# Performance work log

Hardware: AMD Instinct MI355X
Metric: run time of the kernel (lower is better)

## Reference

```python
"""Hybrid chunk-causal streaming-encoder trunk.

DEPTH layers, each one pre-RMSNorm mixer sub-layer with a residual add. The
normalised input goes through ONE combined input projection whose columns are
partitioned among three parallel branches:
  A) forgetting attention (FoX): softmax attention with a data-dependent
     cumulative log-forget-gate bias, per-frame causal, no rotary;
  B) Mamba-2 SSD: grouped B/C, causal depthwise conv on x|B|C, chunked scan,
     D skip, gated grouped RMSNorm with SiLU(z);
  C) differential attention: (softmax1 - lambda * softmax2) V with learned
     lambda, per-head RMSNorm, partial rotary (first quarter of head dims),
     block-causal chunk mask.
A and C carry their own SiLU gate path (Mamba-block widening); B uses its z.
Each branch is projected to D_MODEL, the three are merged by per-channel
sigmoid gates computed from the normalised input, then one output projection.
A final RMSNorm follows the last layer.

Input  x: (BATCH, SEQ, D_MODEL) float32
Output  : (BATCH, SEQ, D_MODEL)
"""
import math
import jax
import jax.numpy as jnp
from jax import lax
import numpy as np

D_MODEL = 1024
BATCH = 16
SEQ = 2048
DEPTH = 2

CHUNK = 64
Q_BLOCK = 128
N_BRANCH = 3
BRANCH_W = D_MODEL
EPS = 1e-6

FOX_HD = 64
FOX_HEADS = BRANCH_W // FOX_HD

SSM_HD = 64
SSM_HEADS = BRANCH_W // SSM_HD
SSM_W = SSM_HEADS * SSM_HD
SSM_GROUPS = 4
SSM_STATE = 128
SSM_CONV_K = 4
SSM_CONV_DIM = SSM_W + 2 * SSM_GROUPS * SSM_STATE

DIFF_HD = 64
DIFF_HEADS = BRANCH_W // (2 * DIFF_HD)
DIFF_QK_W = DIFF_HEADS * 2 * DIFF_HD
DIFF_V_W = DIFF_HEADS * 2 * DIFF_HD
ROPE_THETA = 500000.0
ROT_DIM = DIFF_HD // 4

SPLIT_SIZES = (
    BRANCH_W, BRANCH_W, BRANCH_W, FOX_HEADS, BRANCH_W,
    SSM_W, SSM_CONV_DIM, SSM_HEADS,
    DIFF_QK_W, DIFF_QK_W, DIFF_V_W, DIFF_V_W,
    N_BRANCH * D_MODEL,
)
N_IN = sum(SPLIT_SIZES)


def rmsnorm(x, w):
    x32 = x.astype(jnp.float32)
    y = x32 * lax.rsqrt(jnp.mean(x32 * x32, axis=-1, keepdims=True) + EPS)
    return (y * w.astype(jnp.float32)).astype(x.dtype)


def partial_rope(x, cos, sin):
    half = ROT_DIM // 2
    x1 = x[..., :half]
    x2 = x[..., half:ROT_DIM]
    rest = x[..., ROT_DIM:]
    rot = jnp.concatenate([x1 * cos - x2 * sin, x2 * cos + x1 * sin], axis=-1)
    return jnp.concatenate([rot.astype(x.dtype), rest], axis=-1)


def causal_depthwise_conv(u, w, b):
    y = lax.conv_general_dilated(
        u, w[:, None, :].astype(u.dtype), window_strides=(1,),
        padding=[(SSM_CONV_K - 1, 0)], dimension_numbers=('NWC', 'WIO', 'NWC'),
        feature_group_count=u.shape[-1])
    return y + b


def forgetting_attention(q, k, v, log_f):
    L = q.shape[2]
    F = jnp.cumsum(log_f, axis=-1)
    scale = q.shape[-1] ** -0.5
    outs = []
    for i in range(L // Q_BLOCK):
        q0, q1 = i * Q_BLOCK, (i + 1) * Q_BLOCK
        s = jnp.einsum('bhqd,bhkd->bhqk', q[:, :, q0:q1], k[:, :, :q1]).astype(jnp.float32) * scale
        s = s + F[:, :, q0:q1, None] - F[:, :, None, :q1]
        tq = jnp.arange(q0, q1)[:, None]
        tk = jnp.arange(q1)[None, :]
        s = jnp.where(tk <= tq, s, -jnp.inf)
        p = jax.nn.softmax(s, axis=-1).astype(v.dtype)
        outs.append(jnp.einsum('bhqk,bhkd->bhqd', p, v[:, :, :q1]))
    return jnp.concatenate(outs, axis=2)


def differential_attention(q, k, v, lam):
    L = q.shape[3]
    scale = q.shape[-1] ** -0.5
    outs = []
    for i in range(L // Q_BLOCK):
        q0, q1 = i * Q_BLOCK, (i + 1) * Q_BLOCK
        s = jnp.einsum('bhcqd,bhckd->bhcqk', q[:, :, :, q0:q1], k[:, :, :, :q1]).astype(jnp.float32) * scale
        cq = (jnp.arange(q0, q1) // CHUNK)[:, None]
        ck = (jnp.arange(q1) // CHUNK)[None, :]
        s = jnp.where(ck <= cq, s, -jnp.inf)
        p = jax.nn.softmax(s, axis=-1)
        a = (p[:, :, 0] - lam * p[:, :, 1]).astype(v.dtype)
        outs.append(jnp.einsum('bhqk,bhkd->bhqd', a, v[:, :, :q1]))
    return jnp.concatenate(outs, axis=2)


def ssd_scan(x, dt, a, b, c):
    bsz, L, H, P = x.shape
    G, N = b.shape[-2], b.shape[-1]
    nc = L // CHUNK
    hg = H // G
    x = x.reshape(bsz, nc, CHUNK, G, hg, P)
    dt = dt.reshape(bsz, nc, CHUNK, G, hg)
    b = b.reshape(bsz, nc, CHUNK, G, N)
    c = c.reshape(bsz, nc, CHUNK, G, N)
    xdt = x * dt[..., None].astype(x.dtype)
    a_cs = jnp.cumsum(dt * a.reshape(G, hg), axis=2)
    seg = a_cs[:, :, :, None] - a_cs[:, :, None, :]
    tril = jnp.tril(jnp.ones((CHUNK, CHUNK), dtype=bool))[:, :, None, None]
    decay = jnp.exp(jnp.where(tril, seg, -jnp.inf))
    cb = jnp.einsum('bclgn,bcsgn->bclsg', c, b)
    y_diag = jnp.einsum('bclsg,bclsgh,bcsghp->bclghp', cb, decay, xdt)
    decay_states = jnp.exp(a_cs[:, :, -1:] - a_cs)
    states = jnp.einsum('bcsgn,bcsgh,bcsghp->bcghpn', b, decay_states, xdt)
    chunk_decay = jnp.exp(a_cs[:, :, -1])

    def step(h, inp):
        st, dec = inp
        h_new = h * dec[..., None, None] + st
        return h_new, h

    init = jnp.zeros((bsz, G, hg, P, N), dtype=states.dtype)
    _, prev = lax.scan(step, init, (states.swapaxes(0, 1), chunk_decay.swapaxes(0, 1)))
    prev = prev.swapaxes(0, 1)
    y_off = jnp.einsum('bclgn,bcghpn,bclgh->bclghp', c, prev, jnp.exp(a_cs))
    return (y_diag + y_off).reshape(bsz, L, H, P)


def hybrid_layer(x, layer, norm_w, w_in, b_forget, conv_w, conv_b, dt_bias, a_log,
                 d_skip, ssm_norm_w, diff_lambda, subln_w, w_branch, w_out, cos, sin):
    bsz, L, _ = x.shape
    h = rmsnorm(x, norm_w)
    proj = jnp.einsum('bld,de->ble', h, w_in)
    split_points = np.cumsum(SPLIT_SIZES)[:-1].tolist()
    (fq, fk, fv, ff, fg, sz, sxbc, sdt, dq, dk, dv, dg, mg) = jnp.split(proj, split_points, axis=-1)

    def heads(t, n, d):
        return t.reshape(bsz, L, n, d).transpose(0, 2, 1, 3)
    log_f = jax.nn.log_sigmoid((ff + b_forget).astype(jnp.float32)).transpose(0, 2, 1)
    o_a = forgetting_attention(heads(fq, FOX_HEADS, FOX_HD), heads(fk, FOX_HEADS, FOX_HD),
                               heads(fv, FOX_HEADS, FOX_HD), log_f)
    y_a = o_a.transpose(0, 2, 1, 3).reshape(bsz, L, BRANCH_W) * jax.nn.silu(fg)

    xbc = jax.nn.silu(causal_depthwise_conv(sxbc, conv_w, conv_b))
    gn = SSM_GROUPS * SSM_STATE
    xs, bs, cs = jnp.split(xbc, [SSM_W, SSM_W + gn], axis=-1)
    dt = jax.nn.softplus((sdt + dt_bias).astype(jnp.float32))
    a = -jnp.exp(a_log.astype(jnp.float32))
    xh = xs.reshape(bsz, L, SSM_HEADS, SSM_HD)
    y = ssd_scan(xh, dt, a, bs.reshape(bsz, L, SSM_GROUPS, SSM_STATE),
                 cs.reshape(bsz, L, SSM_GROUPS, SSM_STATE))
    y = (y + xh * d_skip[:, None]).reshape(bsz, L, SSM_W)
    yg = (y * jax.nn.silu(sz)).reshape(bsz, L, SSM_GROUPS, SSM_W // SSM_GROUPS)
    y_b = rmsnorm(yg, jnp.ones((SSM_W // SSM_GROUPS,), jnp.float32)).reshape(bsz, L, SSM_W) * ssm_norm_w

    q = partial_rope(dq.reshape(bsz, L, DIFF_HEADS, 2, DIFF_HD), cos, sin).transpose(0, 2, 3, 1, 4)
    k = partial_rope(dk.reshape(bsz, L, DIFF_HEADS, 2, DIFF_HD), cos, sin).transpose(0, 2, 3, 1, 4)
    v = heads(dv, DIFF_HEADS, 2 * DIFF_HD)
    lam_init = 0.8 - 0.6 * math.exp(-0.3 * layer)
    lp = diff_lambda.astype(jnp.float32)
    lam = jnp.exp(jnp.sum(lp[0] * lp[1])) - jnp.exp(jnp.sum(lp[2] * lp[3])) + lam_init
    o_c = differential_attention(q, k, v, lam)
    o_c = rmsnorm(o_c, subln_w) * (1.0 - lam_init)
    y_c = o_c.transpose(0, 2, 1, 3).reshape(bsz, L, DIFF_V_W) * jax.nn.silu(dg)

    gates = jax.nn.sigmoid(mg).reshape(bsz, L, N_BRANCH, D_MODEL)
    branches = jnp.stack([y_a, y_b, y_c], axis=2)
    proj_br = jnp.einsum('blnw,nwd->blnd', branches, w_branch)
    merged = jnp.sum(gates * proj_br, axis=2)
    return x + jnp.einsum('bld,de->ble', merged, w_out)


def setup_inputs(seed: int = 0) -> dict:
    key = jax.random.key(seed)
    ks = jax.random.split(key, 16)
    f32 = jnp.float32
    x = jax.random.normal(ks[0], (BATCH, SEQ, D_MODEL), f32)
    norm_w = 1.0 + 0.02 * jax.random.normal(ks[1], (DEPTH, D_MODEL), f32)
    w_in = jax.random.normal(ks[2], (DEPTH, D_MODEL, N_IN), f32) * D_MODEL ** -0.5
    b_forget = jax.random.uniform(ks[3], (DEPTH, FOX_HEADS), f32, minval=1.0, maxval=4.0)
    conv_w = jax.random.normal(ks[4], (DEPTH, SSM_CONV_K, SSM_CONV_DIM), f32) * SSM_CONV_K ** -0.5
    conv_b = 0.01 * jax.random.normal(ks[5], (DEPTH, SSM_CONV_DIM), f32)
    dt0 = jnp.exp(jax.random.uniform(ks[6], (DEPTH, SSM_HEADS), f32,
                                     minval=math.log(1e-3), maxval=math.log(1e-1)))
    dt_bias = dt0 + jnp.log(-jnp.expm1(-dt0))
    a_log = jnp.log(jax.random.uniform(ks[7], (DEPTH, SSM_HEADS), f32, minval=1.0, maxval=16.0))
    d_skip = 1.0 + 0.02 * jax.random.normal(ks[8], (DEPTH, SSM_HEADS), f32)
    ssm_norm_w = 1.0 + 0.02 * jax.random.normal(ks[9], (DEPTH, SSM_W), f32)
    diff_lambda = 0.1 * jax.random.normal(ks[10], (DEPTH, 4, DIFF_HD), f32)
    subln_w = 1.0 + 0.02 * jax.random.normal(ks[11], (DEPTH, 2 * DIFF_HD), f32)
    w_branch = jax.random.normal(ks[12], (DEPTH, N_BRANCH, BRANCH_W, D_MODEL), f32) * BRANCH_W ** -0.5
    w_out = jax.random.normal(ks[13], (DEPTH, D_MODEL, D_MODEL), f32) * D_MODEL ** -0.5
    final_norm_w = 1.0 + 0.02 * jax.random.normal(ks[14], (D_MODEL,), f32)
    return {'x': x, 'norm_w': norm_w, 'w_in': w_in, 'b_forget': b_forget, 'conv_w': conv_w,
            'conv_b': conv_b, 'dt_bias': dt_bias, 'a_log': a_log, 'd_skip': d_skip,
            'ssm_norm_w': ssm_norm_w, 'diff_lambda': diff_lambda, 'subln_w': subln_w,
            'w_branch': w_branch, 'w_out': w_out, 'final_norm_w': final_norm_w}


def reference(x, norm_w, w_in, b_forget, conv_w, conv_b, dt_bias, a_log, d_skip,
              ssm_norm_w, diff_lambda, subln_w, w_branch, w_out, final_norm_w):
    L = x.shape[1]
    pos = jnp.arange(L, dtype=jnp.float32)
    inv_freq = ROPE_THETA ** (-jnp.arange(0, ROT_DIM, 2, dtype=jnp.float32) / ROT_DIM)
    ang = pos[:, None] * inv_freq[None, :]
    cos = jnp.cos(ang)[:, None, None, :]
    sin = jnp.sin(ang)[:, None, None, :]
    for layer in range(DEPTH):
        x = hybrid_layer(x, layer, norm_w[layer], w_in[layer], b_forget[layer], conv_w[layer],
                         conv_b[layer], dt_bias[layer], a_log[layer], d_skip[layer],
                         ssm_norm_w[layer], diff_lambda[layer], subln_w[layer],
                         w_branch[layer], w_out[layer], cos, sin)
    return rmsnorm(x, final_norm_w)
```

## Files before the change

### kernel.hip

```cpp
#include <hip/hip_runtime.h>
#include <hip/hip_cooperative_groups.h>
#include <cstdio>
#include <cstdint>
#include <cstddef>
#include <cmath>
namespace cg = cooperative_groups;
namespace pg8 {
#define PG8_LAS __attribute__((address_space(3)))
typedef unsigned short bf16_t;
typedef short bf16x8 __attribute__((ext_vector_type(8)));
typedef float f32x4 __attribute__((ext_vector_type(4)));
typedef unsigned u32x4 __attribute__((ext_vector_type(4)));
constexpr int BM = 256, BK = 64, HALF = 128, HTB = HALF * BK * 2  , STAGE_BYTES = 8 * HTB, NXCD = 8, WGM = 8;

__host__ __device__ __forceinline__ int lds_byte(int r, int c) { const int st = (r >> 4) * 2 + (c >> 5), rr = r & 15, cc = c & 31, ob = rr * 64 + cc * 2; return st * 1024 + (ob ^ (((ob >> 9) & 1) << 5)); }
__host__ __device__ __forceinline__ void stage_rc(int b, int& R, int& C) { const int st = b / 1024, sb = b % 1024, swz = sb ^ (((sb >> 9) & 1) << 5); R = (st >> 1) * 16 + swz / 64; C = (st & 1) * 32 + (swz % 64) / 2; }
__host__ __device__ __forceinline__ int perm32(int rho) { const int n = rho >> 4, i = rho & 15; return 8 * (i >> 2) + 4 * n + (i & 3); }

struct Unit { int pm, pn; };
struct Gemm { const bf16_t* A; const bf16_t* Bt; int M, N, K, lda; };

struct StaticOrder {
    int nM, nN, nwg, G, c;
    __host__ __device__ void init(int M, int N, int G_, int c_) { nM = M / BM; nN = N / BM; nwg = nM * nN; G = G_; c = c_; }
    __host__ __device__ bool next(int i, Unit& u) const {
        const long L = (long)i * G + c; if (L >= nwg) return false;
        int wgid = (int)L; { const int q = nwg / NXCD, r = nwg % NXCD, xcd = wgid % NXCD, off = wgid / NXCD; wgid = (xcd < r ? xcd * (q + 1) : r * (q + 1) + (xcd - r) * q) + off; }
        const int nig = WGM * nN, gid = wgid / nig, fm = gid * WGM, gsz = (nM - fm) < WGM ? (nM - fm) : WGM;
        u.pm = fm + ((wgid % nig) % gsz); u.pn = (wgid % nig) / gsz; return true;
    }
    __device__ __forceinline__ void a_ready(const Unit&) const {}
    __device__ __forceinline__ void done(const Unit&) const {}
};

__device__ __forceinline__ unsigned cvt_pk_bf16(float lo, float hi) { unsigned r; asm volatile("v_cvt_pk_bf16_f32 %0, %1, %2" : "=v"(r) : "v"(lo), "v"(hi)); return r; }

typedef unsigned u32x2 __attribute__((ext_vector_type(2)));
constexpr int LDP = 14336;
__device__ __forceinline__ float silu_f(float v) { return v * __builtin_amdgcn_rcpf(1.0f + __expf(-v)); }
__device__ __forceinline__ float sigm_f(float v) { return __builtin_amdgcn_rcpf(1.0f + __expf(-v)); }
__device__ __forceinline__ float bflo(unsigned w) { return __uint_as_float(w << 16); }
__device__ __forceinline__ float bfhi(unsigned w) { return __uint_as_float(w & 0xffff0000u); }

struct EpiProj {
    static constexpr bool PERM = true, AFTER_DRAIN = false;
    bf16_t* P; float* small; const float* bfg; const float* dtb;
    __device__ __forceinline__ void operator()(const f32x4 (&acc)[2][2][4][2], const Unit& u, int wr, int wc, int fr, int fq) const {
        const int row0 = u.pm * BM + wr * 64 + fr;
        if (u.pn < 56) {
            const int pn = u.pn;
            const int mode = (pn < 12) ? 0 : (pn < 20) ? 1 : (pn < 40) ? 0 : (pn < 44) ? 1 : 2;
            const int col0 = pn * BM + wc * 32 + 8 * fq;
#pragma unroll
            for (int ai = 0; ai < 2; ++ai)
#pragma unroll
                for (int m = 0; m < 4; ++m) { bf16_t* rowp = P + (size_t)(row0 + ai * HALF + m * 16) * LDP + col0;
#pragma unroll
                    for (int bj = 0; bj < 2; ++bj) { f32x4 v0 = acc[ai][bj][m][0], v1 = acc[ai][bj][m][1];
                        if (mode == 1) {
#pragma unroll
                            for (int i = 0; i < 4; ++i) { v0[i] = silu_f(v0[i]); v1[i] = silu_f(v1[i]); } }
                        else if (mode == 2) {
#pragma unroll
                            for (int i = 0; i < 4; ++i) { v0[i] = sigm_f(v0[i]); v1[i] = sigm_f(v1[i]); } }
                        u32x4 w; w.x = cvt_pk_bf16(v0[0], v0[1]); w.y = cvt_pk_bf16(v0[2], v0[3]); w.z = cvt_pk_bf16(v1[0], v1[1]); w.w = cvt_pk_bf16(v1[2], v1[3]);
                        *(u32x4*)(rowp + bj * HALF) = w; } }
        } else if (wc == 0) {
#pragma unroll
            for (int ai = 0; ai < 2; ++ai)
#pragma unroll
                for (int m = 0; m < 4; ++m) { const int row = row0 + ai * HALF + m * 16;
#pragma unroll
                    for (int n = 0; n < 2; ++n) { f32x4 o;
#pragma unroll
                        for (int i = 0; i < 4; ++i) { const int c = 8 * fq + 4 * n + i; const float v = acc[ai][0][m][n][i];
                            if (c < 16) { const float xx = v + bfg[c]; o[i] = fminf(xx, 0.f) - log1pf(expf(-fabsf(xx))); }
                            else { const float xx = v + dtb[c - 16]; o[i] = fmaxf(xx, 0.f) + log1pf(expf(-fabsf(xx))); } }
                        *(f32x4*)(small + (size_t)row * 32 + 8 * fq + 4 * n) = o; } }
        }
    }
};
struct EpiGate {
    static constexpr bool PERM = false, AFTER_DRAIN = false;
    const bf16_t* gate; float* m32; bf16_t* m16; int nidx;
    __device__ __forceinline__ void operator()(const f32x4 (&acc)[2][2][4][2], const Unit& u, int wr, int wc, int fr, int fq) const {
        const int row0 = u.pm * BM + wr * 64 + fr, col0 = u.pn * BM + wc * 32 + 4 * fq;
#pragma unroll
        for (int ai = 0; ai < 2; ++ai)
#pragma unroll
            for (int m = 0; m < 4; ++m) { const int row = row0 + ai * HALF + m * 16;
#pragma unroll
                for (int bj = 0; bj < 2; ++bj)
#pragma unroll
                    for (int n = 0; n < 2; ++n) { const int col = col0 + bj * HALF + n * 16;
                        const u32x2 gw = *(const u32x2*)(gate + (size_t)row * LDP + col);
                        f32x4 v = acc[ai][bj][m][n];
                        v[0] *= bflo(gw.x); v[1] *= bfhi(gw.x); v[2] *= bflo(gw.y); v[3] *= bfhi(gw.y);
                        float* mp = m32 + (size_t)row * 1024 + col; bf16_t* hp = m16 + (size_t)row * 1024 + col;
                        if (nidx == 0) *(f32x4*)mp = v;
                        else { if (nidx == 1) { const u32x2 t2 = *(const u32x2*)hp; v += *(const f32x4*)mp; v[0] += bflo(t2.x); v[1] += bfhi(t2.x); v[2] += bflo(t2.y); v[3] += bfhi(t2.y); }
                            u32x2 w; w.x = cvt_pk_bf16(v[0], v[1]); w.y = cvt_pk_bf16(v[2], v[3]); *(u32x2*)hp = w; } } }
    }
};
struct EpiRes {
    static constexpr bool PERM = false, AFTER_DRAIN = false;
    const float* xin; float* out;
    __device__ __forceinline__ void operator()(const f32x4 (&acc)[2][2][4][2], const Unit& u, int wr, int wc, int fr, int fq) const {
        const int row0 = u.pm * BM + wr * 64 + fr, col0 = u.pn * BM + wc * 32 + 4 * fq;
#pragma unroll
        for (int ai = 0; ai < 2; ++ai)
#pragma unroll
            for (int m = 0; m < 4; ++m) { const size_t off = (size_t)(row0 + ai * HALF + m * 16) * 1024 + col0;
#pragma unroll
                for (int bj = 0; bj < 2; ++bj)
#pragma unroll
                    for (int n = 0; n < 2; ++n) { const f32x4 b = *(const f32x4*)(xin + off + bj * HALF + n * 16); *(f32x4*)(out + off + bj * HALF + n * 16) = b + acc[ai][bj][m][n]; } }
    }
};
template <class Epi, class Sched, bool ALIGN_EPI = false, bool SP2 = false>
__device__ __forceinline__ void gemm_phase(PG8_LAS unsigned char* lds, const Gemm g, const Sched& S, const Epi& E) {
    int tid = threadIdx.x; asm volatile("" : "+v"(tid)); const int wid = __builtin_amdgcn_readfirstlane(tid >> 6), lane = tid & 63, wr = wid >> 2, wc = wid & 3, fr = lane & 15, fq = lane >> 4;
    const int K = g.K, nt = K / BK;
    unsigned voffA[2], voffB[2];
#pragma unroll
    for (int i = 0; i < 2; ++i) { int R, C; stage_rc(tid * 16 + i * 8192, R, C); const int Rb = Epi::PERM ? ((R & ~31) + perm32(R & 31)) : R;
        voffA[i] = (unsigned)(R * g.lda + C) * 2u; voffB[i] = (unsigned)(Rb * K + C) * 2u; }
    const size_t kstep = (size_t)(BK * 2);
    const size_t hstepA = (size_t)HALF * g.lda * 2, hstepB = (size_t)HALF * K * 2;
    const size_t tstepA = 2 * hstepA, tstepB = 2 * hstepB;
    const unsigned ldsw = (unsigned)wid * 1024u;
    const int aoff = lds_byte(wr * 64 + fr, fq * 8), boff = lds_byte(wc * 32 + fr, fq * 8);
#define PG8_SA(b, h) (((b) * 2 + (h)) * HTB)
#define PG8_SB(b, h) ((4 + (b) * 2 + (h)) * HTB)
#define PG8_STAGE(bufoff, gbase, voff) do { _Pragma("unroll") for (int _i = 0; _i < 2; ++_i) \
        __builtin_amdgcn_global_load_lds((const unsigned*)((const char*)(gbase) + (voff)[_i]), (PG8_LAS unsigned*)(lds + (bufoff) + ldsw + _i * 8192), 16, 0, 0); } while (0)
#define PG8_LDA(dst, b, h) do { _Pragma("unroll") for (int m = 0; m < 4; ++m) _Pragma("unroll") for (int k = 0; k < 2; ++k) dst[m][k] = *(const PG8_LAS bf16x8*)(lds + PG8_SA(b, h) + aoff + m * 2048 + k * 1024); } while (0)
#define PG8_LDB(dst, b, h) do { _Pragma("unroll") for (int n = 0; n < 2; ++n) _Pragma("unroll") for (int k = 0; k < 2; ++k) dst[n][k] = *(const PG8_LAS bf16x8*)(lds + PG8_SB(b, h) + boff + n * 2048 + k * 1024); } while (0)
#define PG8_MMA(ai, bj, At, Bt) do { __builtin_amdgcn_s_setprio(1); _Pragma("unroll") for (int m = 0; m < 4; ++m) _Pragma("unroll") for (int n = 0; n < 2; ++n) _Pragma("unroll") for (int k = 0; k < 2; ++k) \
        acc[ai][bj][m][n] = __builtin_amdgcn_mfma_f32_16x16x32_bf16(Bt[n][k], At[m][k], acc[ai][bj][m][n], 0, 0, 0); __builtin_amdgcn_s_setprio(0); } while (0)
#define PG8_WAIT_V(n) asm volatile("s_waitcnt vmcnt(" #n ")" ::: "memory")
#define PG8_WAIT_L(n) asm volatile("s_waitcnt lgkmcnt(" #n ")" ::: "memory")
#define PG8_BAR __builtin_amdgcn_s_barrier()
#define PG8_SCHED __builtin_amdgcn_sched_barrier(0)
    Unit cur, nxt; int ui = 0;
    if (!S.next(0, cur)) return;
    f32x4 acc[2][2][4][2];
#pragma unroll
    for (int a = 0; a < 2; ++a)
#pragma unroll
        for (int b = 0; b < 2; ++b)
#pragma unroll
            for (int m = 0; m < 4; ++m)
#pragma unroll
                for (int n = 0; n < 2; ++n) acc[a][b][m][n] = (f32x4){0.f, 0.f, 0.f, 0.f};
    bf16x8 At[4][2], B0[2][2], B1[2][2];
    const char* cA = (const char*)g.A + (size_t)cur.pm * tstepA; const char* cB = (const char*)g.Bt + (size_t)cur.pn * tstepB;
    S.a_ready(cur);
    if constexpr (SP2) {
        PG8_STAGE(PG8_SB(0, 0), cB, voffB); PG8_STAGE(PG8_SB(0, 1), cB + hstepB, voffB); PG8_STAGE(PG8_SA(0, 0), cA, voffA); PG8_STAGE(PG8_SA(0, 1), cA + hstepA, voffA);
        if (wr == 1) PG8_BAR;
        PG8_WAIT_V(2); PG8_BAR;
        PG8_STAGE(PG8_SB(1, 0), cB + kstep, voffB); PG8_STAGE(PG8_SA(1, 0), cA + kstep, voffA); PG8_STAGE(PG8_SB(1, 1), cB + hstepB + kstep, voffB);
        PG8_WAIT_V(6); PG8_BAR;
    } else {
        PG8_STAGE(PG8_SB(0, 0), cB, voffB); PG8_STAGE(PG8_SA(0, 0), cA, voffA); PG8_STAGE(PG8_SB(0, 1), cB + hstepB, voffB); PG8_STAGE(PG8_SA(0, 1), cA + hstepA, voffA);
        if (wr == 1) PG8_BAR;
        PG8_WAIT_V(4); PG8_BAR;
        PG8_STAGE(PG8_SB(1, 0), cB + kstep, voffB); PG8_STAGE(PG8_SA(1, 0), cA + kstep, voffA); PG8_STAGE(PG8_SB(1, 1), cB + hstepB + kstep, voffB);
        PG8_WAIT_V(6); PG8_BAR;
    }
    for (;;) {
        const bool has_next = S.next(ui + 1, nxt);
        const char* nA = has_next ? (const char*)g.A + (size_t)nxt.pm * tstepA : cA; const char* nB = has_next ? (const char*)g.Bt + (size_t)nxt.pn * tstepB : cB;
        for (int t = 0; t < nt; t += 2) {
            const bool last = (t == nt - 2);
            const char* a1 = cA + (size_t)(t + 1) * kstep;
            const char* a2 = last ? nA : cA + (size_t)(t + 2) * kstep; const char* b2 = last ? nB : cB + (size_t)(t + 2) * kstep;
            const char* a3 = a2 + kstep; const char* b3 = b2 + kstep;
            if (last && has_next) S.a_ready(nxt);
            if constexpr (SP2) {
            PG8_LDB(B0, 0, 0); PG8_LDB(B1, 0, 1); PG8_SCHED; PG8_LDA(At, 0, 0); PG8_STAGE(PG8_SA(1, 1), a1 + hstepA, voffA);
            PG8_WAIT_V(8); PG8_WAIT_L(0); PG8_BAR; PG8_MMA(0, 0, At, B0); PG8_MMA(0, 1, At, B1); PG8_BAR; PG8_SCHED;
            PG8_LDA(At, 0, 1); PG8_STAGE(PG8_SB(0, 0), b2, voffB); PG8_STAGE(PG8_SB(0, 1), b2 + hstepB, voffB); PG8_STAGE(PG8_SA(0, 0), a2, voffA);
            PG8_WAIT_V(8); PG8_WAIT_L(0); PG8_BAR; PG8_MMA(1, 0, At, B0); PG8_MMA(1, 1, At, B1); PG8_BAR; PG8_SCHED;
            PG8_LDB(B0, 1, 0); PG8_LDB(B1, 1, 1); PG8_SCHED; PG8_LDA(At, 1, 0); PG8_STAGE(PG8_SA(0, 1), a2 + hstepA, voffA);
            PG8_WAIT_V(8); PG8_WAIT_L(0); PG8_BAR; PG8_MMA(0, 0, At, B0); PG8_MMA(0, 1, At, B1); PG8_BAR; PG8_SCHED;
            PG8_LDA(At, 1, 1); PG8_STAGE(PG8_SB(1, 0), b3, voffB); PG8_STAGE(PG8_SB(1, 1), b3 + hstepB, voffB); PG8_STAGE(PG8_SA(1, 0), a3, voffA);
            PG8_WAIT_V(8); PG8_WAIT_L(0); PG8_BAR; PG8_MMA(1, 0, At, B0); PG8_MMA(1, 1, At, B1); PG8_BAR; PG8_SCHED;
            } else {
            PG8_LDB(B0, 0, 0); PG8_SCHED; PG8_LDA(At, 0, 0); PG8_STAGE(PG8_SA(1, 1), a1 + hstepA, voffA);
            PG8_WAIT_L(8); PG8_BAR; PG8_WAIT_L(0); PG8_MMA(0, 0, At, B0); PG8_BAR; PG8_SCHED;
            PG8_LDB(B1, 0, 1); PG8_STAGE(PG8_SB(0, 0), b2, voffB);
            PG8_BAR; PG8_WAIT_L(0); PG8_MMA(0, 1, At, B1); PG8_BAR;
            PG8_LDA(At, 0, 1); PG8_STAGE(PG8_SA(0, 0), a2, voffA);
            PG8_BAR; PG8_WAIT_L(0); PG8_MMA(1, 0, At, B0); PG8_BAR; PG8_SCHED;
            PG8_STAGE(PG8_SB(0, 1), b2 + hstepB, voffB);
            PG8_WAIT_V(6); PG8_BAR; PG8_MMA(1, 1, At, B1); PG8_BAR;
            PG8_LDB(B0, 1, 0); PG8_SCHED; PG8_LDA(At, 1, 0); PG8_STAGE(PG8_SA(0, 1), a2 + hstepA, voffA);
            PG8_WAIT_L(8); PG8_BAR; PG8_WAIT_L(0); PG8_MMA(0, 0, At, B0); PG8_BAR; PG8_SCHED;
            PG8_LDB(B1, 1, 1); PG8_STAGE(PG8_SB(1, 0), b3, voffB);
            PG8_BAR; PG8_WAIT_L(0); PG8_MMA(0, 1, At, B1); PG8_BAR;
            PG8_LDA(At, 1, 1); PG8_STAGE(PG8_SA(1, 0), a3, voffA);
            PG8_BAR; PG8_WAIT_L(0); PG8_MMA(1, 0, At, B0); PG8_BAR; PG8_SCHED;
            PG8_STAGE(PG8_SB(1, 1), b3 + hstepB, voffB);
            PG8_WAIT_V(6); PG8_BAR; PG8_MMA(1, 1, At, B1); PG8_BAR;
            }
        }
        if constexpr (ALIGN_EPI) { if (wr == 0) PG8_BAR; }
        if constexpr (!Epi::AFTER_DRAIN) { E(acc, cur, wr, wc, fr, fq); S.done(cur); }
        if (!has_next) break;
#pragma unroll
        for (int a = 0; a < 2; ++a)
#pragma unroll
            for (int b = 0; b < 2; ++b)
#pragma unroll
                for (int m = 0; m < 4; ++m)
#pragma unroll
                    for (int n = 0; n < 2; ++n) acc[a][b][m][n] = (f32x4){0.f, 0.f, 0.f, 0.f};
        cur = nxt; cA = nA; cB = nB; ++ui;
        if constexpr (ALIGN_EPI) { if (wr == 1) PG8_BAR; }
    }
    PG8_WAIT_V(0);
    if constexpr (!ALIGN_EPI) { if (wr == 0) PG8_BAR; }
    PG8_BAR;
    if constexpr (Epi::AFTER_DRAIN) { E.fused(acc, cur, wr, wc, fr, fq, lds, wid, lane); S.done(cur); }
#undef PG8_SA
#undef PG8_SB
#undef PG8_STAGE
#undef PG8_LDA
#undef PG8_LDB
#undef PG8_MMA
#undef PG8_WAIT_V
#undef PG8_WAIT_L
#undef PG8_BAR
#undef PG8_SCHED
}
}

#define LAS __attribute__((address_space(3)))
typedef unsigned short bf16_t;
typedef short bf16x8 __attribute__((ext_vector_type(8)));
typedef short v4i16_t __attribute__((ext_vector_type(4)));
typedef float f32x4 __attribute__((ext_vector_type(4)));
typedef float f32x16 __attribute__((ext_vector_type(16)));
typedef unsigned u32x4 __attribute__((ext_vector_type(4)));
typedef unsigned u32x2 __attribute__((ext_vector_type(2)));
typedef float f32x2 __attribute__((ext_vector_type(2)));

constexpr int DM = 1024, SEQ = 2048, NBATCH = 16, MT = NBATCH * SEQ;
constexpr int GB = 4, TG = GB * SEQ, NGRP = NBATCH / GB;
constexpr int LDP = pg8::LDP, NP = 14592, NIN = 14368;
constexpr int C_FQ = 0, C_FK = 1024, C_FV = 2048, C_FG = 3072, C_SZ = 4096, C_XBC = 5120, C_DQ = 7168, C_DK = 8192, C_DV = 9216, C_DG = 10240, C_MG = 11264;
constexpr float EPS = 1e-6f, LOG2E = 1.4426950408889634f, C2 = 0.125f * 1.4426950408889634f;
constexpr int NTHR = 512, NWAVES = 8;
constexpr int LDS_BYTES = 147456, LDS_MISC = 131072 + 8192;

constexpr size_t WS_CTR = 0, WS_BAR = 32768, WS_ROPE = 65536, WS_LAM = WS_ROPE + 131072, WS_WIN = 1u << 20;
constexpr size_t WS_WBR = WS_WIN + (size_t)2 * NP * 1024 * 2;
constexpr size_t WS_WOUT = WS_WBR + (size_t)6 * 1024 * 1024 * 2;
constexpr size_t WS_H = WS_WOUT + (size_t)2 * 1024 * 1024 * 2;
constexpr size_t WS_PROJ = WS_H + (size_t)MT * 1024 * 2;
constexpr size_t WS_SMALL = WS_PROJ + (size_t)TG * LDP * 2;
constexpr size_t WS_F2 = WS_SMALL + (size_t)TG * 32 * 4;
constexpr size_t WS_CD = WS_F2 + (size_t)GB * 16 * SEQ * 4;
constexpr size_t WS_M32 = WS_CD + 65536;
constexpr size_t WS_M16 = WS_M32 + (size_t)TG * 1024 * 4;
constexpr size_t WS_ST = WS_M16 + (size_t)TG * 1024 * 2;
constexpr size_t WS_END = WS_ST + (size_t)GB * 32 * 16 * 8192 * 4;

struct Args { const float* in[15]; float* out; unsigned char* ws; };

__device__ __forceinline__ unsigned f2bf(float f) { unsigned u = __builtin_bit_cast(unsigned, f); return (u + 0x7fffu + ((u >> 16) & 1u)) >> 16; }
__device__ __forceinline__ unsigned pk2(float lo, float hi) { return pg8::cvt_pk_bf16(lo, hi); }
__device__ __forceinline__ float bflo(unsigned w) { return __uint_as_float(w << 16); }
__device__ __forceinline__ float bfhi(unsigned w) { return __uint_as_float(w & 0xffff0000u); }
__device__ __forceinline__ float bf1(bf16_t b) { return __uint_as_float(((unsigned)b) << 16); }
__device__ __forceinline__ float wave_sum(float v) {
#pragma unroll
    for (int o = 1; o < 64; o <<= 1) v += __shfl_xor(v, o);
    return v;
}
__device__ __forceinline__ int crow(int r, int hi) { return (r & 3) + 8 * (r >> 2) + 4 * hi; }
#define LDS_WAIT() asm volatile("s_waitcnt lgkmcnt(0)" ::: "memory")
#define THREAD_IDS() int tid = threadIdx.x; asm volatile("" : "+v"(tid)); const int lane = tid & 63; const int wave = __builtin_amdgcn_readfirstlane(tid >> 6); (void)lane; (void)wave
#define MFMA32(a, b, c) __builtin_amdgcn_mfma_f32_32x32x16_bf16((a), (b), (c), 0, 0, 0)
#define MFMA16(a, b, c) __builtin_amdgcn_mfma_f32_16x16x32_bf16((a), (b), (c), 0, 0, 0)

__device__ __forceinline__ int next_unit(unsigned* ctr, unsigned char* lds) {
    volatile int* slot = (volatile int*)(lds + LDS_MISC);
    __syncthreads();
    if (threadIdx.x == 0) *slot = (int)atomicAdd(ctr, 1u);
    __syncthreads();
    return *slot;
}

__device__ __forceinline__ int win_src_col(int n) {
    if (n < 3072) return n;
    if (n < 7168) return n + 16;
    if (n < 14336) return n + 32;
    if (n < 14352) return 3072 + (n - 14336);
    if (n < 14368) return 7184 + (n - 14352);
    return -1;
}
template <bool MAP> __device__ __forceinline__ void transpose_item(const float* W, int K, int Nsrc, bf16_t* WT, float* scr, int kb, int nb, int lane) {
    const int k0 = 64 * kb, n0 = 32 * nb;
    const int nn = n0 + (lane & 31); const int src = MAP ? win_src_col(nn) : nn;
#pragma unroll 8
    for (int i = 0; i < 32; ++i) { const int kk = 2 * i + (lane >> 5); scr[kk * 33 + (lane & 31)] = (src >= 0) ? W[(size_t)(k0 + kk) * Nsrc + src] : 0.f; }
    LDS_WAIT();
    const int c = lane & 7;
#pragma unroll
    for (int j = 0; j < 4; ++j) { const int n = (lane >> 3) + 8 * j; const float* s = scr + (8 * c) * 33 + n;
        u32x4 o; o.x = pk2(s[0 * 33], s[1 * 33]); o.y = pk2(s[2 * 33], s[3 * 33]); o.z = pk2(s[4 * 33], s[5 * 33]); o.w = pk2(s[6 * 33], s[7 * 33]);
        *(u32x4*)(WT + (size_t)(n0 + n) * K + k0 + 8 * c) = o; }
    LDS_WAIT();
}
__device__ __forceinline__ void p0_prologue(const Args& a, unsigned char* lds) {
    THREAD_IDS();
    unsigned char* ws = a.ws;
    float* scr = (float*)(lds + wave * 8448);
    const int gw = blockIdx.x * NWAVES + wave, NGW = gridDim.x * NWAVES;
    constexpr int I_IN = 16 * (NP / 32), I_SQ = 16 * 32;
    constexpr int NITEMS = 2 * I_IN + 8 * I_SQ;
    for (int it = gw; it < NITEMS; it += NGW) {
        int r = it;
        if (r < 2 * I_IN) { const int layer = r / I_IN; r -= layer * I_IN;
            transpose_item<true>(a.in[2] + (size_t)layer * 1024 * NIN, 1024, NIN, (bf16_t*)(ws + WS_WIN) + (size_t)layer * NP * 1024, scr, r / (NP / 32), r % (NP / 32), lane); continue; }
        r -= 2 * I_IN;
        if (r < 6 * I_SQ) { const int mi = r / I_SQ; r -= mi * I_SQ;
            transpose_item<false>(a.in[12] + (size_t)mi * 1024 * 1024, 1024, 1024, (bf16_t*)(ws + WS_WBR) + (size_t)mi * 1024 * 1024, scr, r / 32, r % 32, lane); continue; }
        r -= 6 * I_SQ;
        { const int mi = r / I_SQ; r -= mi * I_SQ;
            transpose_item<false>(a.in[13] + (size_t)mi * 1024 * 1024, 1024, 1024, (bf16_t*)(ws + WS_WOUT) + (size_t)mi * 1024 * 1024, scr, r / 32, r % 32, lane); }
    }
    for (int idx = blockIdx.x * NTHR + tid; idx < SEQ * 8; idx += gridDim.x * NTHR) {
        const int pos = idx >> 3, i = idx & 7;
        const float inv = powf(500000.0f, -(float)(2 * i) / 16.0f);
        const float ang = (float)pos * inv;
        ((f32x2*)(ws + WS_ROPE))[idx] = (f32x2){cosf(ang), sinf(ang)};
    }
    if (blockIdx.x == 0) {
        if (tid < 64) ((unsigned*)(ws + WS_CTR))[tid * 64] = 0u;
        if (tid >= 64 && tid < 66) { const int layer = tid - 64; const float* lp = a.in[10] + layer * 256;
            float s1 = 0.f, s2 = 0.f;
            for (int d = 0; d < 64; ++d) { s1 += lp[d] * lp[64 + d]; s2 += lp[128 + d] * lp[192 + d]; }
            const float li = 0.8f - 0.6f * expf(-0.3f * (float)layer);
            ((float*)(ws + WS_LAM))[layer * 2] = expf(s1) - expf(s2) + li; ((float*)(ws + WS_LAM))[layer * 2 + 1] = li; }
    }
}
template <bool TOBF> __device__ __forceinline__ void norm_rows(const float* X, const float* w, bf16_t* ob, float* of) {
    THREAD_IDS();
    const int gw = blockIdx.x * NWAVES + wave, NGW = gridDim.x * NWAVES;
    f32x4 wv[4];
#pragma unroll
    for (int j = 0; j < 4; ++j) wv[j] = ((const f32x4*)w)[64 * j + lane];
    for (int m = gw; m < MT; m += NGW) {
        const f32x4* xr = (const f32x4*)(X + (size_t)m * DM) + lane;
        f32x4 v[4]; float s = 0.f;
#pragma unroll
        for (int j = 0; j < 4; ++j) { v[j] = xr[64 * j]; s += (v[j].x * v[j].x + v[j].y * v[j].y) + (v[j].z * v[j].z + v[j].w * v[j].w); }
        const float rs = rsqrtf(wave_sum(s) * (1.0f / DM) + EPS);
#pragma unroll
        for (int j = 0; j < 4; ++j) { const f32x4 o = v[j] * rs * wv[j];
            if (TOBF) { u32x2 p; p.x = pk2(o.x, o.y); p.y = pk2(o.z, o.w); ((u32x2*)(ob + (size_t)m * DM))[64 * j + lane] = p; }
            else ((f32x4*)(of + (size_t)m * DM))[64 * j + lane] = o; }
    }
}

constexpr int SL_ACS = 0, SL_DT = 1024, SL_PART = 2048, SL_XT = 4096, SL_B = SL_XT + 256 * 144, SL_C = SL_B + 18432;
constexpr int XTP = 144, BNP = 272;

__device__ __forceinline__ void ssd_acs(unsigned char* lds, const float* small, size_t row0, int g, const float* a_log, int wave, int lane) {
    if (wave < 4) {
        const int h = 4 * g + wave;
        const float dt = small[(row0 + lane) * 32 + 16 + h];
        float v = -expf(a_log[h]) * dt;
#pragma unroll
        for (int o = 1; o < 64; o <<= 1) { const float t = __shfl_up(v, o); if (lane >= o) v += t; }
        ((float*)(lds + SL_ACS))[wave * 64 + lane] = v;
        ((float*)(lds + SL_DT))[wave * 64 + lane] = dt;
    }
}
__device__ __forceinline__ void conv8x8(float (&out)[8][8], const bf16_t* xb, int pg, int c, const float* cw, const float* cb) {
    u32x4 raw[11];
#pragma unroll
    for (int i = 0; i < 11; ++i) { const int rr = pg * 8 - 3 + i;
        if (rr >= 0 || c > 0) raw[i] = *(const u32x4*)(xb + (ptrdiff_t)rr * LDP); else raw[i] = (u32x4){0u, 0u, 0u, 0u}; }
    float w[4][8], bias[8];
#pragma unroll
    for (int k = 0; k < 4; ++k) { const f32x4 a = *(const f32x4*)(cw + k * 2048), b = *(const f32x4*)(cw + k * 2048 + 4);
        w[k][0] = a.x; w[k][1] = a.y; w[k][2] = a.z; w[k][3] = a.w; w[k][4] = b.x; w[k][5] = b.y; w[k][6] = b.z; w[k][7] = b.w; }
    { const f32x4 a = *(const f32x4*)cb, b = *(const f32x4*)(cb + 4); bias[0] = a.x; bias[1] = a.y; bias[2] = a.z; bias[3] = a.w; bias[4] = b.x; bias[5] = b.y; bias[6] = b.z; bias[7] = b.w; }
#pragma unroll
    for (int p = 0; p < 8; ++p) {
#pragma unroll
        for (int ch = 0; ch < 8; ++ch) { float s = bias[ch];
#pragma unroll
            for (int k = 0; k < 4; ++k) { const unsigned wd = raw[p + k][ch >> 1]; const float u = (ch & 1) ? bfhi(wd) : bflo(wd); s += w[k][ch] * u; }
            out[p][ch] = pg8::silu_f(s); }
    }
}
__device__ __forceinline__ void put_T(unsigned char* img, int chrow0, int s0, const float (&v)[8][8]) {
#pragma unroll
    for (int ch = 0; ch < 8; ++ch) { u32x4 o; o.x = pk2(v[0][ch], v[1][ch]); o.y = pk2(v[2][ch], v[3][ch]); o.z = pk2(v[4][ch], v[5][ch]); o.w = pk2(v[6][ch], v[7][ch]);
        *(u32x4*)(img + (chrow0 + ch) * XTP + s0 * 2) = o; }
}
__device__ __forceinline__ void put_N(unsigned char* img, int n0, int s0, const float (&v)[8][8]) {
#pragma unroll
    for (int p = 0; p < 8; ++p) { u32x4 o; o.x = pk2(v[p][0], v[p][1]); o.y = pk2(v[p][2], v[p][3]); o.z = pk2(v[p][4], v[p][5]); o.w = pk2(v[p][6], v[p][7]);
        *(u32x4*)(img + (s0 + p) * BNP + n0 * 2) = o; }
}

__device__ __forceinline__ void ssd_states_unit(const Args& a, int layer, int u, unsigned char* lds) {
    THREAD_IDS();
    const int g = u & 3, c = (u >> 2) & 31, bl = u >> 7;
    unsigned char* ws = a.ws;
    const bf16_t* PROJ = (const bf16_t*)(ws + WS_PROJ);
    const size_t row0 = (size_t)bl * SEQ + c * 64;
    ssd_acs(lds, (const float*)(ws + WS_SMALL), row0, g, a.in[7] + layer * 16, wave, lane);
    __syncthreads();
    const float* ACS = (const float*)(lds + SL_ACS); const float* DTL = (const float*)(lds + SL_DT);
    const int cgi = tid & 63, pg = tid >> 6;
    if (cgi < 48) {
        const int chx = (cgi < 32) ? (g * 256 + cgi * 8) : (1024 + g * 128 + (cgi - 32) * 8);
        float v[8][8];
        conv8x8(v, PROJ + row0 * LDP + C_XBC + chx, pg, c, a.in[4] + (size_t)layer * 4 * 2048 + chx, a.in[5] + layer * 2048 + chx);
        if (cgi < 32) { const int hh = cgi >> 3; const float al = ACS[hh * 64 + 63];
#pragma unroll
            for (int p = 0; p < 8; ++p) { const int s = pg * 8 + p; const float sc = __expf(al - ACS[hh * 64 + s]) * DTL[hh * 64 + s];
#pragma unroll
                for (int ch = 0; ch < 8; ++ch) v[p][ch] *= sc; }
            put_T(lds + SL_XT, cgi * 8, pg * 8, v);
        } else put_T(lds + SL_B, (cgi - 32) * 8, pg * 8, v);
    }
    __syncthreads();
    const int fr = lane & 15, fq = lane >> 4, hh = wave >> 1, nh = wave & 1;
    f32x4 acc[4][4];
#pragma unroll
    for (int i = 0; i < 4; ++i)
#pragma unroll
        for (int j = 0; j < 4; ++j) acc[i][j] = (f32x4){0.f, 0.f, 0.f, 0.f};
#pragma unroll
    for (int ks = 0; ks < 2; ++ks) {
        bf16x8 af[4], bf[4];
#pragma unroll
        for (int i = 0; i < 4; ++i) af[i] = *(const bf16x8*)(lds + SL_B + (64 * nh + 16 * i + fr) * XTP + (32 * ks + 8 * fq) * 2);
#pragma unroll
        for (int j = 0; j < 4; ++j) bf[j] = *(const bf16x8*)(lds + SL_XT + (hh * 64 + 16 * j + fr) * XTP + (32 * ks + 8 * fq) * 2);
#pragma unroll
        for (int i = 0; i < 4; ++i)
#pragma unroll
            for (int j = 0; j < 4; ++j) acc[i][j] = MFMA16(af[i], bf[j], acc[i][j]);
    }
    const int h = 4 * g + hh;
    float* ST = (float*)(ws + WS_ST) + ((size_t)(bl * 32 + c) * 16 + h) * 8192;
#pragma unroll
    for (int i = 0; i < 4; ++i)
#pragma unroll
        for (int j = 0; j < 4; ++j) *(f32x4*)(ST + (16 * j + fr) * 128 + 64 * nh + 16 * i + 4 * fq) = acc[i][j];
    if (tid < 4) ((float*)(ws + WS_CD))[(bl * 32 + c) * 16 + 4 * g + tid] = __expf(ACS[tid * 64 + 63]);
}

__device__ __forceinline__ void ssd_scan_unit(const Args& a, int u) {
    THREAD_IDS();
    const int qt = u & 3, h = (u >> 2) & 15, bl = u >> 6;
    float* ST = (float*)(a.ws + WS_ST); const float* CD = (const float*)(a.ws + WS_CD);
    const int e = qt * 2048 + tid * 4;
    f32x4 sv[32];
#pragma unroll
    for (int c = 0; c < 32; ++c) sv[c] = *(const f32x4*)(ST + ((size_t)(bl * 32 + c) * 16 + h) * 8192 + e);
    f32x4 hc = (f32x4){0.f, 0.f, 0.f, 0.f};
#pragma unroll
    for (int c = 0; c < 32; ++c) { const float dec = CD[(bl * 32 + c) * 16 + h];
        *(f32x4*)(ST + ((size_t)(bl * 32 + c) * 16 + h) * 8192 + e) = hc; hc = hc * dec + sv[c]; }
}

__device__ __forceinline__ void ssd_out_unit(const Args& a, int layer, int u, unsigned char* lds, bool dry = false) {
    THREAD_IDS();
    const int g = u & 3, c = (u >> 2) & 31, bl = u >> 7;
    unsigned char* ws = a.ws;
    bf16_t* PROJ = (bf16_t*)(ws + WS_PROJ);
    const size_t row0 = (size_t)bl * SEQ + c * 64;
    ssd_acs(lds, (const float*)(ws + WS_SMALL), row0, g, a.in[7] + layer * 16, wave, lane);
    const int cgi = tid & 63, pg = tid >> 6;
    {
        const int chx = (cgi < 32) ? (g * 256 + cgi * 8) : (cgi < 48) ? (1024 + g * 128 + (cgi - 32) * 8) : (1536 + g * 128 + (cgi - 48) * 8);
        float v[8][8];
        conv8x8(v, PROJ + row0 * LDP + C_XBC + chx, pg, c, a.in[4] + (size_t)layer * 4 * 2048 + chx, a.in[5] + layer * 2048 + chx);
        if (cgi < 32) put_T(lds + SL_XT, cgi * 8, pg * 8, v);
        else if (cgi < 48) put_N(lds + SL_B, (cgi - 32) * 8, pg * 8, v);
        else put_N(lds + SL_C, (cgi - 48) * 8, pg * 8, v);
    }
    __syncthreads();
    const float* ACS = (const float*)(lds + SL_ACS); const float* DTL = (const float*)(lds + SL_DT);
    const int fr = lane & 15, fq = lane >> 4, hh = wave >> 1, lh = wave & 1, h = 4 * g + hh;
    const float* PV = (const float*)(ws + WS_ST) + ((size_t)(bl * 32 + c) * 16 + h) * 8192;
    f32x4 acc[4][2], dd[4][2];
#pragma unroll
    for (int i = 0; i < 4; ++i)
#pragma unroll
        for (int j = 0; j < 2; ++j) { acc[i][j] = (f32x4){0.f, 0.f, 0.f, 0.f}; dd[i][j] = (f32x4){0.f, 0.f, 0.f, 0.f}; }
#pragma unroll
    for (int ks = 0; ks < 4; ++ks) {
        bf16x8 cf[2];
#pragma unroll
        for (int lt = 0; lt < 2; ++lt) cf[lt] = *(const bf16x8*)(lds + SL_C + (32 * lh + 16 * lt + fr) * BNP + (32 * ks + 8 * fq) * 2);
#pragma unroll
        for (int pt = 0; pt < 4; ++pt) { const float* pp = PV + (16 * pt + fr) * 128 + 32 * ks + 8 * fq;
            const f32x4 x0 = *(const f32x4*)pp, x1 = *(const f32x4*)(pp + 4);
            u32x4 w; w.x = pk2(x0.x, x0.y); w.y = pk2(x0.z, x0.w); w.z = pk2(x1.x, x1.y); w.w = pk2(x1.z, x1.w);
            const bf16x8 af = __builtin_bit_cast(bf16x8, w);
#pragma unroll
            for (int lt = 0; lt < 2; ++lt) acc[pt][lt] = MFMA16(af, cf[lt], acc[pt][lt]); }
#pragma unroll
        for (int st = 0; st < 4; ++st) if (st < 2 || lh) { const bf16x8 bfv = *(const bf16x8*)(lds + SL_B + (16 * st + fr) * BNP + (32 * ks + 8 * fq) * 2);
#pragma unroll
            for (int lt = 0; lt < 2; ++lt) dd[st][lt] = MFMA16(bfv, cf[lt], dd[st][lt]); }
    }
    float acl[2];
#pragma unroll
    for (int lt = 0; lt < 2; ++lt) { acl[lt] = ACS[hh * 64 + 32 * lh + 16 * lt + fr]; const float e = __expf(acl[lt]);
#pragma unroll
        for (int pt = 0; pt < 4; ++pt) acc[pt][lt] *= e; }
#pragma unroll
    for (int st = 0; st < 4; ++st) if (st < 2 || lh) {
#pragma unroll
        for (int r = 0; r < 4; ++r) { const int s = 16 * st + 4 * fq + r; const float as = ACS[hh * 64 + s], ds = DTL[hh * 64 + s];
#pragma unroll
            for (int lt = 0; lt < 2; ++lt) { const int l = 32 * lh + 16 * lt + fr; dd[st][lt][r] = (s <= l) ? dd[st][lt][r] * __expf(acl[lt] - as) * ds : 0.f; } }
    }
#pragma unroll
    for (int kk = 0; kk < 2; ++kk) if (kk == 0 || lh) {
        bf16x8 mb[2];
#pragma unroll
        for (int lt = 0; lt < 2; ++lt) { u32x4 w; w.x = pk2(dd[2 * kk][lt][0], dd[2 * kk][lt][1]); w.y = pk2(dd[2 * kk][lt][2], dd[2 * kk][lt][3]);
            w.z = pk2(dd[2 * kk + 1][lt][0], dd[2 * kk + 1][lt][1]); w.w = pk2(dd[2 * kk + 1][lt][2], dd[2 * kk + 1][lt][3]); mb[lt] = __builtin_bit_cast(bf16x8, w); }
#pragma unroll
        for (int pt = 0; pt < 4; ++pt) { const unsigned char* xr = lds + SL_XT + (hh * 64 + 16 * pt + fr) * XTP + (32 * kk + 4 * fq) * 2;
            const u32x2 lo = *(const u32x2*)xr, hi2 = *(const u32x2*)(xr + 32);
            const bf16x8 af = __builtin_bit_cast(bf16x8, (u32x4){lo.x, lo.y, hi2.x, hi2.y});
#pragma unroll
            for (int lt = 0; lt < 2; ++lt) acc[pt][lt] = MFMA16(af, mb[lt], acc[pt][lt]); }
    }
    const float dsk = a.in[8][layer * 16 + h];
    float ss[2] = {0.f, 0.f};
#pragma unroll
    for (int lt = 0; lt < 2; ++lt) { const int l = 32 * lh + 16 * lt + fr;
#pragma unroll
        for (int pt = 0; pt < 4; ++pt) { const int p4 = 16 * pt + 4 * fq;
            const u32x2 zw = *(const u32x2*)(PROJ + (row0 + l) * LDP + C_SZ + h * 64 + p4);
            const float zz[4] = {bflo(zw.x), bfhi(zw.x), bflo(zw.y), bfhi(zw.y)};
#pragma unroll
            for (int r = 0; r < 4; ++r) { const float xv = bf1(*(const bf16_t*)(lds + SL_XT + (hh * 64 + p4 + r) * XTP + l * 2));
                const float y = (acc[pt][lt][r] + xv * dsk) * zz[r]; acc[pt][lt][r] = y; ss[lt] += y * y; } } }
#pragma unroll
    for (int lt = 0; lt < 2; ++lt) { ss[lt] += __shfl_xor(ss[lt], 16); ss[lt] += __shfl_xor(ss[lt], 32);
        if (fq == 0) ((float*)(lds + SL_PART))[hh * 64 + 32 * lh + 16 * lt + fr] = ss[lt]; }
    __syncthreads();
    const float* nw = a.in[9] + layer * 1024 + h * 64;
#pragma unroll
    for (int lt = 0; lt < 2; ++lt) { const int l = 32 * lh + 16 * lt + fr; const float* pr = (const float*)(lds + SL_PART);
        const float tot = (pr[l] + pr[64 + l]) + (pr[128 + l] + pr[192 + l]);
        const float rs = rsqrtf(tot * (1.0f / 256.0f) + EPS);
#pragma unroll
        for (int pt = 0; pt < 4; ++pt) { const int p4 = 16 * pt + 4 * fq; const f32x4 wv = *(const f32x4*)(nw + p4);
            u32x2 o; o.x = pk2(acc[pt][lt][0] * rs * wv.x, acc[pt][lt][1] * rs * wv.y); o.y = pk2(acc[pt][lt][2] * rs * wv.z, acc[pt][lt][3] * rs * wv.w);
            if (dry) *(u32x2*)((bf16_t*)(ws + WS_M16) + (row0 + l) * 1024 + h * 64 + p4) = o; else *(u32x2*)(PROJ + (row0 + l) * LDP + C_SZ + h * 64 + p4) = o; } }
}

__device__ __forceinline__ void fcum_unit(const Args& a, int fu) {
    THREAD_IDS();
    const int task = fu * 8 + wave, bl = task >> 4, h = task & 15;
    const float* sm = (const float*)(a.ws + WS_SMALL) + ((size_t)bl * SEQ + lane * 32) * 32 + h;
    float v[32]; float run = 0.f;
#pragma unroll
    for (int i = 0; i < 32; ++i) { run += sm[i * 32]; v[i] = run; }
    float sc = run;
#pragma unroll
    for (int o = 1; o < 64; o <<= 1) { const float t = __shfl_up(sc, o); if (lane >= o) sc += t; }
    const float off = sc - run;
    float* F = (float*)(a.ws + WS_F2) + (size_t)task * SEQ + lane * 32;
#pragma unroll
    for (int i = 0; i < 32; i += 4) *(f32x4*)(F + i) = (f32x4){(off + v[i]) * LOG2E, (off + v[i + 1]) * LOG2E, (off + v[i + 2]) * LOG2E, (off + v[i + 3]) * LOG2E};
}
__device__ __forceinline__ void rope_unit(const Args& a, int ru) {
    THREAD_IDS();
    const int row = ru * 64 + (tid >> 3), j = tid & 7, pos = row & (SEQ - 1);
    bf16_t* PROJ = (bf16_t*)(a.ws + WS_PROJ);
    const f32x2* cs = (const f32x2*)(a.ws + WS_ROPE) + pos * 8;
    f32x2 t[8];
#pragma unroll
    for (int i = 0; i < 8; ++i) t[i] = cs[i];
#pragma unroll
    for (int k = 0; k < 4; ++k) { const int hc = 4 * j + k; const int col = (hc < 16) ? (C_DQ + hc * 64) : (C_DK + (hc - 16) * 64);
        u32x4* p = (u32x4*)(PROJ + (size_t)row * LDP + col);
        const u32x4 a1 = p[0], a2 = p[1]; u32x4 o1, o2;
#pragma unroll
        for (int w = 0; w < 4; ++w) {
            const float x1l = bflo(a1[w]), x1h = bfhi(a1[w]), x2l = bflo(a2[w]), x2h = bfhi(a2[w]);
            const f32x2 c0 = t[2 * w], c1 = t[2 * w + 1];
            o1[w] = pk2(x1l * c0.x - x2l * c0.y, x1h * c1.x - x2h * c1.y);
            o2[w] = pk2(x2l * c0.x + x1l * c0.y, x2h * c1.x + x1h * c1.y); }
        p[0] = o1; p[1] = o2; }
}

__device__ __forceinline__ v4i16_t vtr(const unsigned char* p) { return __builtin_amdgcn_ds_read_tr16_b64_v4i16((LAS v4i16_t*)(LAS unsigned char*)p); }
__device__ __forceinline__ float max3f(float a, float b, float c) { float r; asm("v_max3_f32 %0, %1, %2, %3" : "=v"(r) : "v"(a), "v"(b), "v"(c)); return r; }
template <int DV, bool FOX>
__device__ __forceinline__ void attn_pass(f32x16 (&o)[DV / 32], float& l_out, const bf16_t* Qw, const bf16_t* Kb, const bf16_t* Vb, const float* F2,
                                          int q0, unsigned char* lds) {
    THREAD_IDS(); const int wid = wave;
    constexpr int KP = 144, VP = DV * 2 + 64, OFF_K = 0, OFF_V = 64 * KP, OFF_F = OFF_V + 64 * VP, STAGE = OFF_F + 256, NV = DV / 64;
    const int r32 = lane & 31, hi = lane >> 5;
    const int NT = (q0 + 256) / 64, my_nt = (q0 + 32 * wid) / 64 + 1;
    bf16x8 qf[4];
#pragma unroll
    for (int d0 = 0; d0 < 4; ++d0) qf[d0] = *(const bf16x8*)(Qw + (size_t)r32 * LDP + d0 * 16 + hi * 8);
    float m = -INFINITY, l = 0.f;
#pragma unroll
    for (int i = 0; i < DV / 32; ++i)
#pragma unroll
        for (int r = 0; r < 16; ++r) o[i][r] = 0.f;
    u32x4 kreg, vreg[NV]; float freg = 0.f;
    const int krow = tid >> 3, kch = tid & 7;
#define ATT_LOAD(t) do { kreg = *(const u32x4*)(Kb + (size_t)(64 * (t) + krow) * LDP + kch * 8); \
        _Pragma("unroll") for (int i_ = 0; i_ < NV; ++i_) { const int idx_ = tid + 512 * i_; const int vr_ = (DV == 64) ? (idx_ >> 3) : (idx_ >> 4), vc_ = (DV == 64) ? (idx_ & 7) : (idx_ & 15); \
            vreg[i_] = *(const u32x4*)(Vb + (size_t)(64 * (t) + vr_) * LDP + vc_ * 8); } \
        if (FOX && tid < 64) freg = F2[64 * (t) + tid]; } while (0)
#define ATT_STORE(sb_) do { *(u32x4*)((sb_) + OFF_K + krow * KP + kch * 16) = kreg; \
        _Pragma("unroll") for (int i_ = 0; i_ < NV; ++i_) { const int idx_ = tid + 512 * i_; const int vr_ = (DV == 64) ? (idx_ >> 3) : (idx_ >> 4), vc_ = (DV == 64) ? (idx_ & 7) : (idx_ & 15); \
            *(u32x4*)((sb_) + OFF_V + vr_ * VP + vc_ * 16) = vreg[i_]; } \
        if (FOX && tid < 64) ((float*)((sb_) + OFF_F))[tid] = freg; } while (0)
    __syncthreads();
    ATT_LOAD(0); ATT_STORE(lds);
    if (NT > 1) ATT_LOAD(1);
    __syncthreads();
    for (int t = 0; t < NT; ++t) {
        const unsigned char* sb = lds + (t & 1) * STAGE;
        if (t < my_nt) {
            f32x16 p0, p1;
#pragma unroll
            for (int r = 0; r < 16; ++r) { p0[r] = 0.f; p1[r] = 0.f; }
#pragma unroll
            for (int d0 = 0; d0 < 4; ++d0) {
                const bf16x8 k0 = *(const bf16x8*)(sb + OFF_K + r32 * KP + d0 * 32 + hi * 16);
                const bf16x8 k1 = *(const bf16x8*)(sb + OFF_K + (32 + r32) * KP + d0 * 32 + hi * 16);
                p0 = MFMA32(k0, qf[d0], p0); p1 = MFMA32(k1, qf[d0], p1);
            }
            if (FOX) {
                const float* fk = (const float*)(sb + OFF_F);
#pragma unroll
                for (int g4 = 0; g4 < 4; ++g4) { const f32x4 fa = *(const f32x4*)(fk + 8 * g4 + 4 * hi), fb = *(const f32x4*)(fk + 32 + 8 * g4 + 4 * hi);
#pragma unroll
                    for (int i = 0; i < 4; ++i) { p0[4 * g4 + i] = p0[4 * g4 + i] * C2 - fa[i]; p1[4 * g4 + i] = p1[4 * g4 + i] * C2 - fb[i]; } }
                if (t == my_nt - 1) { const int qpos = q0 + 32 * wid + r32;
#pragma unroll
                    for (int r = 0; r < 16; ++r) { const int kp = 64 * t + crow(r, hi); if (kp > qpos) p0[r] = -INFINITY; if (kp + 32 > qpos) p1[r] = -INFINITY; } }
            } else {
#pragma unroll
                for (int r = 0; r < 16; ++r) { p0[r] *= C2; p1[r] *= C2; }
            }
            float ma = max3f(p0[0], p0[1], p1[0]), mb = max3f(p0[2], p0[3], p1[1]);
            ma = max3f(ma, p1[2], p1[3]);
#pragma unroll
            for (int r = 4; r < 16; r += 4) { ma = max3f(ma, p0[r], p0[r + 1]); mb = max3f(mb, p0[r + 2], p0[r + 3]); ma = max3f(ma, p1[r], p1[r + 1]); mb = max3f(mb, p1[r + 2], p1[r + 3]); }
            float mx = max3f(ma, mb, ma);
            mx = max3f(mx, __shfl_xor(mx, 32), mx);
            if (__any(mx > m)) {
                const float mn = max3f(m, mx, mx), alpha = __builtin_amdgcn_exp2f(m - mn);
                m = mn; l *= alpha;
#pragma unroll
                for (int i = 0; i < DV / 32; ++i)
#pragma unroll
                    for (int r = 0; r < 16; ++r) o[i][r] *= alpha;
            }
            float rsa = 0.f, rsb = 0.f;
#pragma unroll
            for (int r = 0; r < 16; ++r) { p0[r] = __builtin_amdgcn_exp2f(p0[r] - m); p1[r] = __builtin_amdgcn_exp2f(p1[r] - m); rsa += p0[r]; rsb += p1[r]; }
            l += rsa + rsb;
            bf16x8 pf[4];
            { u32x4 w;
              w.x = pk2(p0[0], p0[1]); w.y = pk2(p0[2], p0[3]); w.z = pk2(p0[4], p0[5]); w.w = pk2(p0[6], p0[7]); pf[0] = __builtin_bit_cast(bf16x8, w);
              w.x = pk2(p0[8], p0[9]); w.y = pk2(p0[10], p0[11]); w.z = pk2(p0[12], p0[13]); w.w = pk2(p0[14], p0[15]); pf[1] = __builtin_bit_cast(bf16x8, w);
              w.x = pk2(p1[0], p1[1]); w.y = pk2(p1[2], p1[3]); w.z = pk2(p1[4], p1[5]); w.w = pk2(p1[6], p1[7]); pf[2] = __builtin_bit_cast(bf16x8, w);
              w.x = pk2(p1[8], p1[9]); w.y = pk2(p1[10], p1[11]); w.z = pk2(p1[12], p1[13]); w.w = pk2(p1[14], p1[15]); pf[3] = __builtin_bit_cast(bf16x8, w); }
            const unsigned char* vb = sb + OFF_V + (4 * hi + ((lane & 15) >> 2)) * VP + (16 * ((lane >> 4) & 1) + 4 * (lane & 3)) * 2;
#pragma unroll
            for (int ks = 0; ks < 4; ++ks)
#pragma unroll
                for (int dvt = 0; dvt < DV / 32; ++dvt) {
                    const v4i16_t lo = vtr(vb + 16 * ks * VP + dvt * 64), h8 = vtr(vb + (16 * ks + 8) * VP + dvt * 64);
                    const bf16x8 vf = (bf16x8){lo[0], lo[1], lo[2], lo[3], h8[0], h8[1], h8[2], h8[3]};
                    o[dvt] = MFMA32(vf, pf[ks], o[dvt]);
                }
        }
        if (t + 1 < NT) { ATT_STORE(lds + ((t + 1) & 1) * STAGE); if (t + 2 < NT) ATT_LOAD(t + 2); }
        __syncthreads();
    }
#undef ATT_LOAD
#undef ATT_STORE
    l_out = l + __shfl_xor(l, 32);
}

__device__ __forceinline__ void fox_unit(const Args& a, int bh, int qb, unsigned char* lds, bool dry = false) {
    THREAD_IDS(); const int wid = wave;
    const int bl = bh >> 4, h = bh & 15, q0 = qb * 256, r32 = lane & 31, hi = lane >> 5;
    bf16_t* PROJ = (bf16_t*)(a.ws + WS_PROJ);
    const size_t rowb = (size_t)bl * SEQ;
    f32x16 o[2]; float l;
    attn_pass<64, true>(o, l, PROJ + (rowb + q0 + 32 * wid) * LDP + C_FQ + h * 64, PROJ + rowb * LDP + C_FK + h * 64, PROJ + rowb * LDP + C_FV + h * 64,
                        (const float*)(a.ws + WS_F2) + (size_t)bh * SEQ, q0, lds);
    const float inv = 1.0f / l;
    bf16_t* orow = PROJ + (rowb + q0 + 32 * wid + r32) * LDP;
    bf16_t* owr = dry ? (bf16_t*)(a.ws + WS_M16) + (rowb + q0 + 32 * wid + r32) * 1024 : orow + C_FQ;
#pragma unroll
    for (int dvt = 0; dvt < 2; ++dvt)
#pragma unroll
        for (int g4 = 0; g4 < 4; ++g4) { const int dv = 32 * dvt + 8 * g4 + 4 * hi;
            const u32x2 gw = *(const u32x2*)(orow + C_FG + h * 64 + dv);
            u32x2 w; w.x = pk2(o[dvt][4 * g4] * inv * bflo(gw.x), o[dvt][4 * g4 + 1] * inv * bfhi(gw.x)); w.y = pk2(o[dvt][4 * g4 + 2] * inv * bflo(gw.y), o[dvt][4 * g4 + 3] * inv * bfhi(gw.y));
            *(u32x2*)(owr + h * 64 + dv) = w; }
}
__device__ __forceinline__ void diff_unit(const Args& a, int layer, int bh, int qb, unsigned char* lds, bool dry = false) {
    THREAD_IDS(); const int wid = wave;
    const int bl = bh >> 3, h = bh & 7, q0 = qb * 256, r32 = lane & 31, hi = lane >> 5;
    bf16_t* PROJ = (bf16_t*)(a.ws + WS_PROJ);
    const size_t rowb = (size_t)bl * SEQ;
    const float lam = ((const float*)(a.ws + WS_LAM))[layer * 2], lami = ((const float*)(a.ws + WS_LAM))[layer * 2 + 1];
    f32x16 o1[4]; float l1, l2;
    float* scr = (float*)(a.ws + WS_M32) + ((size_t)((bh * 8 + qb) * 8 + wid) * 64 + lane) * 64;
    attn_pass<128, false>(o1, l1, PROJ + (rowb + q0 + 32 * wid) * LDP + C_DQ + h * 128, PROJ + rowb * LDP + C_DK + h * 128, PROJ + rowb * LDP + C_DV + h * 128, nullptr, q0, lds);
    { const float inv = 1.0f / l1;
#pragma unroll
      for (int i = 0; i < 4; ++i)
#pragma unroll
          for (int r = 0; r < 16; r += 4) *(f32x4*)(scr + i * 16 + r) = (f32x4){o1[i][r] * inv, o1[i][r + 1] * inv, o1[i][r + 2] * inv, o1[i][r + 3] * inv}; }
    attn_pass<128, false>(o1, l2, PROJ + (rowb + q0 + 32 * wid) * LDP + C_DQ + h * 128 + 64, PROJ + rowb * LDP + C_DK + h * 128 + 64, PROJ + rowb * LDP + C_DV + h * 128, nullptr, q0, lds);
    const float sc2 = lam / l2; float ss = 0.f;
#pragma unroll
    for (int i = 0; i < 4; ++i)
#pragma unroll
        for (int r = 0; r < 16; r += 4) { const f32x4 c1 = *(const f32x4*)(scr + i * 16 + r);
#pragma unroll
            for (int k = 0; k < 4; ++k) { const float v = c1[k] - sc2 * o1[i][r + k]; o1[i][r + k] = v; ss += v * v; } }
    ss += __shfl_xor(ss, 32);
    const float rs = rsqrtf(ss * (1.0f / 128.0f) + EPS) * (1.0f - lami);
    bf16_t* orow = PROJ + (rowb + q0 + 32 * wid + r32) * LDP;
    const float* sw = a.in[11] + layer * 128;
    bf16_t* owr = dry ? (bf16_t*)(a.ws + WS_M16) + (rowb + q0 + 32 * wid + r32) * 1024 : orow + C_DQ;
#pragma unroll
    for (int dvt = 0; dvt < 4; ++dvt)
#pragma unroll
        for (int g4 = 0; g4 < 4; ++g4) { const int dv = 32 * dvt + 8 * g4 + 4 * hi;
            const u32x2 gw = *(const u32x2*)(orow + C_DG + h * 128 + dv); const f32x4 wv = *(const f32x4*)(sw + dv);
            u32x2 w; w.x = pk2(o1[dvt][4 * g4] * rs * wv.x * bflo(gw.x), o1[dvt][4 * g4 + 1] * rs * wv.y * bfhi(gw.x));
            w.y = pk2(o1[dvt][4 * g4 + 2] * rs * wv.z * bflo(gw.y), o1[dvt][4 * g4 + 3] * rs * wv.w * bfhi(gw.y));
            *(u32x2*)(owr + h * 128 + dv) = w; }
}

#define XB_TMO      128
#define XB_XCNT(j)  (256  + 64 * (j))
#define XB_XSUB(j)  (1280 + 64 * (j))
#define XB_XGEN(j)  (2304 + 64 * (j))
#define XB_TOP      3328
#define XB_TOPGEN   3392
#define XCD_BAR_WORDS 3456
#define XB_SPIN_CAP (1u << 18)

__device__ __forceinline__ unsigned xb_ld(unsigned* p)              { return __hip_atomic_load(p, __ATOMIC_RELAXED, __HIP_MEMORY_SCOPE_AGENT); }
__device__ __forceinline__ unsigned xb_add(unsigned* p, unsigned v) { return __hip_atomic_fetch_add(p, v, __ATOMIC_RELAXED, __HIP_MEMORY_SCOPE_AGENT); }
__device__ __forceinline__ unsigned xb_xcc_id() { return (unsigned)__builtin_amdgcn_s_getreg((3 << 11) | 20) & 0xFu; }
#define XB_SPIN(cond, bar) do { unsigned _sp = 0; while (cond) { __builtin_amdgcn_s_sleep(1); \
    if ((++_sp & 255u) == 0u) { if (xb_ld(&(bar)[XB_TMO])) break; if (_sp > XB_SPIN_CAP) { atomicAdd(&(bar)[XB_TMO], 1u); break; } } } } while (0)

struct XcdBarrier {
    unsigned* bar; unsigned x;
    volatile LAS unsigned* st;
};

__device__ __forceinline__ XcdBarrier xcd_barrier_post(unsigned* bar, volatile LAS unsigned* st) {
    XcdBarrier b; b.bar = bar; b.x = xb_xcc_id(); b.st = st;
    if (threadIdx.x == 0) (void)xb_add(&bar[XB_XCNT(b.x)], 1u);
    return b;
}
__device__ __forceinline__ void xcd_barrier_complete(unsigned* bar, unsigned x, unsigned& nloc, unsigned& nx) {
    const unsigned G = gridDim.x * gridDim.y * gridDim.z;
    unsigned sum, cnt, mine, sp = 0u;
    for (;;) {
        sum = 0u; cnt = 0u; mine = 0u;
#pragma unroll
        for (unsigned j = 0; j < 16; ++j) { const unsigned c = xb_ld(&bar[XB_XCNT(j)]); sum += c; cnt += (c > 0u) ? 1u : 0u; mine = (j == x) ? c : mine; }
        if (sum == G) break;
        __builtin_amdgcn_s_sleep(1);
        if ((++sp & 255u) == 0u) { if (xb_ld(&bar[XB_TMO])) break; if (sp > XB_SPIN_CAP) { atomicAdd(&bar[XB_TMO], 1u); break; } }
    }
    nloc = mine > 0u ? mine : 1u; nx = cnt > 0u ? cnt : 1u;
}

__device__ __forceinline__ void xcd_barrier(const XcdBarrier& b) {
    asm volatile("s_waitcnt vmcnt(0)" ::: "memory");
    __syncthreads();
    if (threadIdx.x == 0) {
        unsigned* bar = b.bar;
        __builtin_amdgcn_s_waitcnt(0);
        unsigned nloc = b.st[0], nx = b.st[1];
        if (nloc == 0u) { xcd_barrier_complete(bar, b.x, nloc, nx); b.st[0] = nloc; b.st[1] = nx; }
        const unsigned old = xb_add(&bar[XB_XSUB(b.x)], 1u);
        const unsigned gen = old / nloc;
        if (old + 1u == (gen + 1u) * nloc) {
            __builtin_amdgcn_fence(__ATOMIC_RELEASE, "agent");
            asm volatile("s_waitcnt vmcnt(0)" ::: "memory");
            const unsigned og = xb_add(&bar[XB_TOP], 1u);
            const unsigned tg = og / nx;
            if (og + 1u == (tg + 1u) * nx) xb_add(&bar[XB_TOPGEN], 1u);
            else XB_SPIN(xb_ld(&bar[XB_TOPGEN]) == tg, bar);
            __builtin_amdgcn_fence(__ATOMIC_ACQUIRE, "agent");
            xb_add(&bar[XB_XGEN(b.x)], 1u);
            asm volatile("s_waitcnt vmcnt(0)" ::: "memory");
        } else {
            XB_SPIN(xb_ld(&bar[XB_XGEN(b.x)]) == gen, bar);
            __builtin_amdgcn_fence(__ATOMIC_ACQUIRE, "agent");
            asm volatile("s_waitcnt vmcnt(0)" ::: "memory");
        }
    }
    __syncthreads();
}

__global__ void __launch_bounds__(NTHR, 2) hybrid_fwd(Args args) {
    extern __shared__ __attribute__((aligned(16))) unsigned char lds[];
    cg::grid_group grid = cg::this_grid();
    unsigned char* ws = args.ws;
    unsigned* CTR = (unsigned*)(ws + WS_CTR);
    LAS unsigned char* ldsl = (LAS unsigned char*)lds;

#ifndef PHM
#define PHM 0xffff
#endif
    { volatile LAS unsigned* st0 = (volatile LAS unsigned*)(ldsl + LDS_MISC + 64); if (threadIdx.x < 2) st0[threadIdx.x] = 0u; }
    if (blockIdx.x == 0) { unsigned* bw = (unsigned*)(ws + WS_BAR); for (int i = threadIdx.x; i < XCD_BAR_WORDS; i += NTHR) bw[i] = 0u; }
    __syncthreads();
    p0_prologue(args, lds);
    grid.sync();
    const XcdBarrier xbar = xcd_barrier_post((unsigned*)(ws + WS_BAR), (volatile LAS unsigned*)(ldsl + LDS_MISC + 64));
#define GRID_SYNC() xcd_barrier(xbar)
    for (int layer = 0; layer < 2; ++layer) {
        const float* xin = (layer == 0) ? args.in[0] : args.out;
        if (PHM & 2) norm_rows<true>(xin, args.in[1] + layer * 1024, (bf16_t*)(ws + WS_H), nullptr);
        GRID_SYNC();
        for (int g = 0; g < NGRP; ++g) {
            const int pass = layer * NGRP + g;
            if (PHM & 4) { pg8::Gemm gm{(const bf16_t*)(ws + WS_H) + (size_t)g * TG * 1024, (const bf16_t*)(ws + WS_WIN) + (size_t)layer * NP * 1024, TG, NP, 1024, 1024};
              pg8::StaticOrder S; S.init(TG, NP, (int)gridDim.x, (int)blockIdx.x);
              pg8::EpiProj E{(bf16_t*)(ws + WS_PROJ), (float*)(ws + WS_SMALL), args.in[3] + layer * 16, args.in[6] + layer * 16};
              pg8::gemm_phase<pg8::EpiProj, pg8::StaticOrder, true, true>(ldsl, gm, S, E); }
            if (g > 0 && blockIdx.x >= 128) {
              pg8::Gemm gm{(const bf16_t*)(ws + WS_M16), (const bf16_t*)(ws + WS_WOUT) + (size_t)layer * 1024 * 1024, TG, 1024, 1024, 1024};
              pg8::StaticOrder S; S.init(TG, 1024, (int)gridDim.x, (int)blockIdx.x - 128);
              pg8::EpiRes E{xin + (size_t)(g - 1) * TG * 1024, args.out + (size_t)(g - 1) * TG * 1024};
              pg8::gemm_phase<pg8::EpiRes, pg8::StaticOrder, true, true>(ldsl, gm, S, E); }
            GRID_SYNC();
#ifndef EXPER
#define EXPER 0
#endif
            if (EXPER == 2) { pg8::Gemm gm{(const bf16_t*)(ws + WS_H) + (size_t)g * TG * 1024, (const bf16_t*)(ws + WS_WIN) + (size_t)layer * NP * 1024, TG, NP, 1024, 1024};
              pg8::StaticOrder S; S.init(TG, NP, (int)gridDim.x, (int)blockIdx.x);
              pg8::EpiProj E{(bf16_t*)(ws + WS_PROJ), (float*)(ws + WS_SMALL), args.in[3] + layer * 16, args.in[6] + layer * 16};
              pg8::gemm_phase<pg8::EpiProj, pg8::StaticOrder, true, true>(ldsl, gm, S, E); GRID_SYNC(); }
            if (EXPER == 3) { unsigned* ctr = CTR + (24 + pass) * 64;
              for (;;) { const int u = next_unit(ctr, lds); if (u >= 512) break; ssd_states_unit(args, layer, u, lds); } GRID_SYNC(); }
            if (EXPER == 5) { for (int q = 0; q < 10; ++q) GRID_SYNC(); }
            { unsigned* ctr = CTR + (pass * 3 + 0) * 64;
              for (;;) { const int u = next_unit(ctr, lds); if (u >= 648) break;
                  if (u < 8) fcum_unit(args, u);
                  else if (u < 136) rope_unit(args, u - 8);
                  else ssd_states_unit(args, layer, u - 136, lds); } }
            GRID_SYNC();
            if (EXPER == 1) { unsigned* ctr = CTR + (24 + pass) * 64;
              for (;;) { const int u = next_unit(ctr, lds); if (u >= 768) break;
                  if (u < 256) diff_unit(args, layer, u & 31, 7 - (u >> 5), lds, true);
                  else { const int j = u - 256; fox_unit(args, j & 63, 7 - (j >> 6), lds, true); } } GRID_SYNC(); }
            { unsigned* ctr = CTR + (pass * 3 + 1) * 64;
              for (;;) { const int u = next_unit(ctr, lds); if (u >= 1024) break;
                  if (u < 256) ssd_scan_unit(args, u);
                  else if (u < 512) { const int j = u - 256; diff_unit(args, layer, j & 31, 7 - (j >> 5), lds); }
                  else { const int j = u - 512; fox_unit(args, j & 63, 7 - (j >> 6), lds); } } }
            GRID_SYNC();
            if (EXPER == 3) { unsigned* ctr = CTR + (32 + pass) * 64;
              for (;;) { const int u = next_unit(ctr, lds); if (u >= 512) break; ssd_out_unit(args, layer, u, lds, true); } GRID_SYNC(); }
            { const int n = (blockIdx.x < 128) ? 0 : 2;
              const int ycol = (n == 0) ? C_FQ : C_DQ;
              pg8::Gemm gm{(const bf16_t*)(ws + WS_PROJ) + ycol, (const bf16_t*)(ws + WS_WBR) + (size_t)(layer * 3 + n) * 1024 * 1024, TG, 1024, 1024, LDP};
              pg8::StaticOrder S; S.init(TG, 1024, (int)gridDim.x, (int)(blockIdx.x & 127));
              pg8::EpiGate E{(const bf16_t*)(ws + WS_PROJ) + C_MG + n * 1024, (float*)(ws + WS_M32), (bf16_t*)(ws + WS_M16), n};
              pg8::gemm_phase<pg8::EpiGate, pg8::StaticOrder, true, true>(ldsl, gm, S, E); }
            { unsigned* ctr = CTR + (pass * 3 + 2) * 64;
              for (;;) { const int u = next_unit(ctr, lds); if (u >= 512) break; ssd_out_unit(args, layer, u, lds); } }
            GRID_SYNC();
            { pg8::Gemm gm{(const bf16_t*)(ws + WS_PROJ) + C_SZ, (const bf16_t*)(ws + WS_WBR) + (size_t)(layer * 3 + 1) * 1024 * 1024, TG, 1024, 1024, LDP};
              pg8::StaticOrder S; S.init(TG, 1024, (int)gridDim.x, (int)blockIdx.x);
              pg8::EpiGate E{(const bf16_t*)(ws + WS_PROJ) + C_MG + 1024, (float*)(ws + WS_M32), (bf16_t*)(ws + WS_M16), 1};
              pg8::gemm_phase<pg8::EpiGate, pg8::StaticOrder, true, true>(ldsl, gm, S, E); }
            GRID_SYNC();
        }
        { pg8::Gemm gm{(const bf16_t*)(ws + WS_M16), (const bf16_t*)(ws + WS_WOUT) + (size_t)layer * 1024 * 1024, TG, 1024, 1024, 1024};
          pg8::StaticOrder S; S.init(TG, 1024, (int)gridDim.x, (int)blockIdx.x);
          pg8::EpiRes E{xin + (size_t)(NGRP - 1) * TG * 1024, args.out + (size_t)(NGRP - 1) * TG * 1024};
          pg8::gemm_phase<pg8::EpiRes, pg8::StaticOrder, true, true>(ldsl, gm, S, E); }
        GRID_SYNC();
    }
    if (PHM & 4096) norm_rows<false>(args.out, args.in[14], nullptr, args.out);
}

extern "C" void kernel_launch(void* const* d_in, const int* in_sizes, int n_in, void* d_out, int out_size, void* d_ws, size_t ws_size, hipStream_t stream) {
    static int grid = 0;
    if (grid == 0) {
        if (n_in != 15 || out_size != MT * DM || ws_size < WS_END) { fprintf(stderr, "kernel_launch: unexpected shapes (n_in %d out %d ws %zu need %zu)\n", n_in, out_size, ws_size, (size_t)WS_END); grid = -1; return; }
        int dev = 0, cus = 0, per_cu = 0;
        hipGetDevice(&dev); hipDeviceGetAttribute(&cus, hipDeviceAttributeMultiprocessorCount, dev);
        if (hipFuncSetAttribute((const void*)hybrid_fwd, hipFuncAttributeMaxDynamicSharedMemorySize, LDS_BYTES) != hipSuccess) { fprintf(stderr, "kernel_launch: hipFuncSetAttribute failed\n"); grid = -1; return; }
        if (hipOccupancyMaxActiveBlocksPerMultiprocessor(&per_cu, (const void*)hybrid_fwd, NTHR, LDS_BYTES) != hipSuccess || per_cu < 1) { fprintf(stderr, "kernel_launch: occupancy query gave %d\n", per_cu); per_cu = 1; }
        (void)hipGetLastError();
        grid = cus * 1;
    }
    if (grid < 0) return;
    Args a{};
    for (int i = 0; i < 15; ++i) a.in[i] = (const float*)d_in[i];
    a.out = (float*)d_out; a.ws = (unsigned char*)d_ws;
    void* kargs[] = {&a};
    hipError_t e = hipLaunchCooperativeKernel((const void*)hybrid_fwd, dim3(grid), dim3(NTHR), kargs, LDS_BYTES, stream);
    if (e != hipSuccess) fprintf(stderr, "kernel_launch: cooperative launch failed: %s (grid %d)\n", hipGetErrorString(e), grid);
}
```

Measured before the change: 6.355 ms.

## Keep wave ids and pointers scalar, use bpermute reductions, cheaper softplus epilogue

Passes the wave index into every sub-phase as an SGPR value and computes the lane index with mbcnt, so thread-id arithmetic stays in scalar registers. Workspace pointers and blockIdx are pinned to SGPRs. Shuffles are replaced with explicit ds_bpermute helpers. The softplus/log-sigmoid epilogue now reads biases staged in the workspace as vectors and uses fast __logf/__expf instead of branchy log1pf/expf. The SSD scan is split into two 16-chunk halves to cut register pressure, and attention preloads K/V fragments before the MFMAs. Fast log/exp slightly changes accuracy.

Result: faster. 6.057 ms (-4.7%).

```diff
diff --git a/kernel.hip b/kernel.hip
--- a/kernel.hip
+++ b/kernel.hip
@@ -44,8 +44,9 @@
 
 struct EpiProj {
     static constexpr bool PERM = true, AFTER_DRAIN = false;
-    bf16_t* P; float* small; const float* bfg; const float* dtb;
+    bf16_t* P; float* small; const float* sbias;
     __device__ __forceinline__ void operator()(const f32x4 (&acc)[2][2][4][2], const Unit& u, int wr, int wc, int fr, int fq) const {
+        asm volatile("" : "+v"(fr));
         const int row0 = u.pm * BM + wr * 64 + fr;
         if (u.pn < 56) {
             const int pn = u.pn;
@@ -66,6 +67,8 @@
                         u32x4 w; w.x = cvt_pk_bf16(v0[0], v0[1]); w.y = cvt_pk_bf16(v0[2], v0[3]); w.z = cvt_pk_bf16(v1[0], v1[1]); w.w = cvt_pk_bf16(v1[2], v1[3]);
                         *(u32x4*)(rowp + bj * HALF) = w; } }
         } else if (wc == 0) {
+            const float* sbp = sbias; asm volatile("" : "+s"(sbp));
+            f32x4 bb[2]; bb[0] = *(const f32x4*)(sbp + 8 * fq); bb[1] = *(const f32x4*)(sbp + 8 * fq + 4);
 #pragma unroll
             for (int ai = 0; ai < 2; ++ai)
 #pragma unroll
@@ -74,8 +77,9 @@
                     for (int n = 0; n < 2; ++n) { f32x4 o;
 #pragma unroll
                         for (int i = 0; i < 4; ++i) { const int c = 8 * fq + 4 * n + i; const float v = acc[ai][0][m][n][i];
-                            if (c < 16) { const float xx = v + bfg[c]; o[i] = fminf(xx, 0.f) - log1pf(expf(-fabsf(xx))); }
-                            else { const float xx = v + dtb[c - 16]; o[i] = fmaxf(xx, 0.f) + log1pf(expf(-fabsf(xx))); } }
+                            const float xx = v + bb[n][i];
+                            const float sp = __logf(1.0f + __expf(-fabsf(xx)));
+                            o[i] = (c < 16) ? (fminf(xx, 0.f) - sp) : (fmaxf(xx, 0.f) + sp); }
                         *(f32x4*)(small + (size_t)row * 32 + 8 * fq + 4 * n) = o; } }
         }
     }
@@ -84,6 +88,7 @@
     static constexpr bool PERM = false, AFTER_DRAIN = false;
     const bf16_t* gate; float* m32; bf16_t* m16; int nidx;
     __device__ __forceinline__ void operator()(const f32x4 (&acc)[2][2][4][2], const Unit& u, int wr, int wc, int fr, int fq) const {
+        asm volatile("" : "+v"(fr));
         const int row0 = u.pm * BM + wr * 64 + fr, col0 = u.pn * BM + wc * 32 + 4 * fq;
 #pragma unroll
         for (int ai = 0; ai < 2; ++ai)
@@ -106,6 +111,7 @@
     static constexpr bool PERM = false, AFTER_DRAIN = false;
     const float* xin; float* out;
     __device__ __forceinline__ void operator()(const f32x4 (&acc)[2][2][4][2], const Unit& u, int wr, int wc, int fr, int fq) const {
+        asm volatile("" : "+v"(fr));
         const int row0 = u.pm * BM + wr * 64 + fr, col0 = u.pn * BM + wc * 32 + 4 * fq;
 #pragma unroll
         for (int ai = 0; ai < 2; ++ai)
@@ -118,8 +124,8 @@
     }
 };
 template <class Epi, class Sched, bool ALIGN_EPI = false, bool SP2 = false>
-__device__ __forceinline__ void gemm_phase(PG8_LAS unsigned char* lds, const Gemm g, const Sched& S, const Epi& E) {
-    int tid = threadIdx.x; asm volatile("" : "+v"(tid)); const int wid = __builtin_amdgcn_readfirstlane(tid >> 6), lane = tid & 63, wr = wid >> 2, wc = wid & 3, fr = lane & 15, fq = lane >> 4;
+__device__ __forceinline__ void gemm_phase(PG8_LAS unsigned char* lds, const Gemm g, const Sched& S, const Epi& E, int w0) {
+    int lane_; asm volatile("v_mbcnt_lo_u32_b32 %0, -1, 0\n\tv_mbcnt_hi_u32_b32 %0, -1, %0" : "=v"(lane_)); int wid = w0; asm volatile("" : "+s"(wid)); const int tid = wid * 64 + lane_, lane = tid & 63, wr = wid >> 2, wc = wid & 3, fr = lane & 15, fq = lane >> 4;
     const int K = g.K, nt = K / BK;
     unsigned voffA[2], voffB[2];
 #pragma unroll
@@ -275,21 +281,25 @@
 __device__ __forceinline__ float bflo(unsigned w) { return __uint_as_float(w << 16); }
 __device__ __forceinline__ float bfhi(unsigned w) { return __uint_as_float(w & 0xffff0000u); }
 __device__ __forceinline__ float bf1(bf16_t b) { return __uint_as_float(((unsigned)b) << 16); }
-__device__ __forceinline__ float wave_sum(float v) {
-#pragma unroll
-    for (int o = 1; o < 64; o <<= 1) v += __shfl_xor(v, o);
+__device__ __forceinline__ float lx_xor(float v, int mask, int lane) { return __int_as_float(__builtin_amdgcn_ds_bpermute((lane ^ mask) << 2, __float_as_int(v))); }
+__device__ __forceinline__ float lx_up(float v, int d, int lane) { return __int_as_float(__builtin_amdgcn_ds_bpermute((lane - d) << 2, __float_as_int(v))); }
+__device__ __forceinline__ float wave_sum(float v, int lane) {
+#pragma unroll
+    for (int o = 1; o < 64; o <<= 1) v += lx_xor(v, o, lane);
     return v;
 }
 __device__ __forceinline__ int crow(int r, int hi) { return (r & 3) + 8 * (r >> 2) + 4 * hi; }
 #define LDS_WAIT() asm volatile("s_waitcnt lgkmcnt(0)" ::: "memory")
-#define THREAD_IDS() int tid = threadIdx.x; asm volatile("" : "+v"(tid)); const int lane = tid & 63; const int wave = __builtin_amdgcn_readfirstlane(tid >> 6); (void)lane; (void)wave
+#define THREAD_IDS() int lane; asm volatile("v_mbcnt_lo_u32_b32 %0, -1, 0\n\tv_mbcnt_hi_u32_b32 %0, -1, %0" : "=v"(lane)); int wave = w0; asm volatile("" : "+s"(wave)); const int tid = wave * 64 + lane; (void)tid
 #define MFMA32(a, b, c) __builtin_amdgcn_mfma_f32_32x32x16_bf16((a), (b), (c), 0, 0, 0)
 #define MFMA16(a, b, c) __builtin_amdgcn_mfma_f32_16x16x32_bf16((a), (b), (c), 0, 0, 0)
 
-__device__ __forceinline__ int next_unit(unsigned* ctr, unsigned char* lds) {
+__device__ __forceinline__ int lbx() { int b = (int)blockIdx.x; asm volatile("" : "+s"(b)); return b; }
+__device__ __forceinline__ unsigned char* wsl(unsigned char* p) { asm volatile("" : "+s"(p)); return p; }
+__device__ __forceinline__ int next_unit(unsigned* ctr, unsigned char* lds, int w0) {
     volatile int* slot = (volatile int*)(lds + LDS_MISC);
     __syncthreads();
-    if (threadIdx.x == 0) *slot = (int)atomicAdd(ctr, 1u);
+    if (w0 == 0) { int lane; asm volatile("v_mbcnt_lo_u32_b32 %0, -1, 0\n\tv_mbcnt_hi_u32_b32 %0, -1, %0" : "=v"(lane)); if (lane == 0) *slot = (int)atomicAdd(ctr, 1u); }
     __syncthreads();
     return *slot;
 }
@@ -315,9 +325,9 @@
         *(u32x4*)(WT + (size_t)(n0 + n) * K + k0 + 8 * c) = o; }
     LDS_WAIT();
 }
-__device__ __forceinline__ void p0_prologue(const Args& a, unsigned char* lds) {
+__device__ __forceinline__ void p0_prologue(const Args& a, unsigned char* lds, int w0) {
     THREAD_IDS();
-    unsigned char* ws = a.ws;
+    unsigned char* ws = wsl(a.ws);
     float* scr = (float*)(lds + wave * 8448);
     const int gw = blockIdx.x * NWAVES + wave, NGW = gridDim.x * NWAVES;
     constexpr int I_IN = 16 * (NP / 32), I_SQ = 16 * 32;
@@ -341,6 +351,8 @@
     }
     if (blockIdx.x == 0) {
         if (tid < 64) ((unsigned*)(ws + WS_CTR))[tid * 64] = 0u;
+        if (tid >= 128 && tid < 192) { const int k = tid - 128, layer = k >> 5, c = k & 31;
+            ((float*)(ws + WS_LAM))[16 + k] = (c < 16) ? a.in[3][layer * 16 + c] : a.in[6][layer * 16 + c - 16]; }
         if (tid >= 64 && tid < 66) { const int layer = tid - 64; const float* lp = a.in[10] + layer * 256;
             float s1 = 0.f, s2 = 0.f;
             for (int d = 0; d < 64; ++d) { s1 += lp[d] * lp[64 + d]; s2 += lp[128 + d] * lp[192 + d]; }
@@ -348,7 +360,7 @@
             ((float*)(ws + WS_LAM))[layer * 2] = expf(s1) - expf(s2) + li; ((float*)(ws + WS_LAM))[layer * 2 + 1] = li; }
     }
 }
-template <bool TOBF> __device__ __forceinline__ void norm_rows(const float* X, const float* w, bf16_t* ob, float* of) {
+template <bool TOBF> __device__ __forceinline__ void norm_rows(const float* X, const float* w, bf16_t* ob, float* of, int w0) {
     THREAD_IDS();
     const int gw = blockIdx.x * NWAVES + wave, NGW = gridDim.x * NWAVES;
     f32x4 wv[4];
@@ -359,7 +371,7 @@
         f32x4 v[4]; float s = 0.f;
 #pragma unroll
         for (int j = 0; j < 4; ++j) { v[j] = xr[64 * j]; s += (v[j].x * v[j].x + v[j].y * v[j].y) + (v[j].z * v[j].z + v[j].w * v[j].w); }
-        const float rs = rsqrtf(wave_sum(s) * (1.0f / DM) + EPS);
+        const float rs = rsqrtf(wave_sum(s, lane) * (1.0f / DM) + EPS);
 #pragma unroll
         for (int j = 0; j < 4; ++j) { const f32x4 o = v[j] * rs * wv[j];
             if (TOBF) { u32x2 p; p.x = pk2(o.x, o.y); p.y = pk2(o.z, o.w); ((u32x2*)(ob + (size_t)m * DM))[64 * j + lane] = p; }
@@ -376,7 +388,7 @@
         const float dt = small[(row0 + lane) * 32 + 16 + h];
         float v = -expf(a_log[h]) * dt;
 #pragma unroll
-        for (int o = 1; o < 64; o <<= 1) { const float t = __shfl_up(v, o); if (lane >= o) v += t; }
+        for (int o = 1; o < 64; o <<= 1) { const float t = lx_up(v, o, lane); if (lane >= o) v += t; }
         ((float*)(lds + SL_ACS))[wave * 64 + lane] = v;
         ((float*)(lds + SL_DT))[wave * 64 + lane] = dt;
     }
@@ -411,10 +423,10 @@
         *(u32x4*)(img + (s0 + p) * BNP + n0 * 2) = o; }
 }
 
-__device__ __forceinline__ void ssd_states_unit(const Args& a, int layer, int u, unsigned char* lds) {
+__device__ __forceinline__ void ssd_states_unit(const Args& a, int layer, int u, unsigned char* lds, int w0) {
     THREAD_IDS();
     const int g = u & 3, c = (u >> 2) & 31, bl = u >> 7;
-    unsigned char* ws = a.ws;
+    unsigned char* ws = wsl(a.ws);
     const bf16_t* PROJ = (const bf16_t*)(ws + WS_PROJ);
     const size_t row0 = (size_t)bl * SEQ + c * 64;
     ssd_acs(lds, (const float*)(ws + WS_SMALL), row0, g, a.in[7] + layer * 16, wave, lane);
@@ -461,24 +473,28 @@
     if (tid < 4) ((float*)(ws + WS_CD))[(bl * 32 + c) * 16 + 4 * g + tid] = __expf(ACS[tid * 64 + 63]);
 }
 
-__device__ __forceinline__ void ssd_scan_unit(const Args& a, int u) {
+__device__ __forceinline__ void ssd_scan_unit(const Args& a, int u, int w0) {
     THREAD_IDS();
     const int qt = u & 3, h = (u >> 2) & 15, bl = u >> 6;
-    float* ST = (float*)(a.ws + WS_ST); const float* CD = (const float*)(a.ws + WS_CD);
+    float* ST = (float*)(wsl(a.ws) + WS_ST); const float* CD = (const float*)(wsl(a.ws) + WS_CD);
     const int e = qt * 2048 + tid * 4;
-    f32x4 sv[32];
-#pragma unroll
-    for (int c = 0; c < 32; ++c) sv[c] = *(const f32x4*)(ST + ((size_t)(bl * 32 + c) * 16 + h) * 8192 + e);
-    f32x4 hc = (f32x4){0.f, 0.f, 0.f, 0.f};
-#pragma unroll
-    for (int c = 0; c < 32; ++c) { const float dec = CD[(bl * 32 + c) * 16 + h];
-        *(f32x4*)(ST + ((size_t)(bl * 32 + c) * 16 + h) * 8192 + e) = hc; hc = hc * dec + sv[c]; }
-}
-
-__device__ __forceinline__ void ssd_out_unit(const Args& a, int layer, int u, unsigned char* lds, bool dry = false) {
+    float z0 = 0.f; asm volatile("" : "+v"(z0));
+    f32x4 hc = (f32x4){z0, z0, z0, z0};
+#pragma unroll 1
+    for (int c0 = 0; c0 < 32; c0 += 16) {
+        f32x4 sv[16];
+#pragma unroll
+        for (int c = 0; c < 16; ++c) sv[c] = *(const f32x4*)(ST + ((size_t)(bl * 32 + c0 + c) * 16 + h) * 8192 + e);
+#pragma unroll
+        for (int c = 0; c < 16; ++c) { const float dec = CD[(bl * 32 + c0 + c) * 16 + h];
+            *(f32x4*)(ST + ((size_t)(bl * 32 + c0 + c) * 16 + h) * 8192 + e) = hc; hc = hc * dec + sv[c]; }
+    }
+}
+
+__device__ __forceinline__ void ssd_out_unit(const Args& a, int layer, int u, unsigned char* lds, int w0, bool dry = false) {
     THREAD_IDS();
     const int g = u & 3, c = (u >> 2) & 31, bl = u >> 7;
-    unsigned char* ws = a.ws;
+    unsigned char* ws = wsl(a.ws);
     bf16_t* PROJ = (bf16_t*)(ws + WS_PROJ);
     const size_t row0 = (size_t)bl * SEQ + c * 64;
     ssd_acs(lds, (const float*)(ws + WS_SMALL), row0, g, a.in[7] + layer * 16, wave, lane);
@@ -554,7 +570,7 @@
             for (int r = 0; r < 4; ++r) { const float xv = bf1(*(const bf16_t*)(lds + SL_XT + (hh * 64 + p4 + r) * XTP + l * 2));
                 const float y = (acc[pt][lt][r] + xv * dsk) * zz[r]; acc[pt][lt][r] = y; ss[lt] += y * y; } } }
 #pragma unroll
-    for (int lt = 0; lt < 2; ++lt) { ss[lt] += __shfl_xor(ss[lt], 16); ss[lt] += __shfl_xor(ss[lt], 32);
+    for (int lt = 0; lt < 2; ++lt) { ss[lt] += lx_xor(ss[lt], 16, lane); ss[lt] += lx_xor(ss[lt], 32, lane);
         if (fq == 0) ((float*)(lds + SL_PART))[hh * 64 + 32 * lh + 16 * lt + fr] = ss[lt]; }
     __syncthreads();
     const float* nw = a.in[9] + layer * 1024 + h * 64;
@@ -568,26 +584,26 @@
             if (dry) *(u32x2*)((bf16_t*)(ws + WS_M16) + (row0 + l) * 1024 + h * 64 + p4) = o; else *(u32x2*)(PROJ + (row0 + l) * LDP + C_SZ + h * 64 + p4) = o; } }
 }
 
-__device__ __forceinline__ void fcum_unit(const Args& a, int fu) {
+__device__ __forceinline__ void fcum_unit(const Args& a, int fu, int w0) {
     THREAD_IDS();
     const int task = fu * 8 + wave, bl = task >> 4, h = task & 15;
-    const float* sm = (const float*)(a.ws + WS_SMALL) + ((size_t)bl * SEQ + lane * 32) * 32 + h;
+    const float* sm = (const float*)(wsl(a.ws) + WS_SMALL) + ((size_t)bl * SEQ + lane * 32) * 32 + h;
     float v[32]; float run = 0.f;
 #pragma unroll
     for (int i = 0; i < 32; ++i) { run += sm[i * 32]; v[i] = run; }
     float sc = run;
 #pragma unroll
-    for (int o = 1; o < 64; o <<= 1) { const float t = __shfl_up(sc, o); if (lane >= o) sc += t; }
+    for (int o = 1; o < 64; o <<= 1) { const float t = lx_up(sc, o, lane); if (lane >= o) sc += t; }
     const float off = sc - run;
-    float* F = (float*)(a.ws + WS_F2) + (size_t)task * SEQ + lane * 32;
+    float* F = (float*)(wsl(a.ws) + WS_F2) + (size_t)task * SEQ + lane * 32;
 #pragma unroll
     for (int i = 0; i < 32; i += 4) *(f32x4*)(F + i) = (f32x4){(off + v[i]) * LOG2E, (off + v[i + 1]) * LOG2E, (off + v[i + 2]) * LOG2E, (off + v[i + 3]) * LOG2E};
 }
-__device__ __forceinline__ void rope_unit(const Args& a, int ru) {
+__device__ __forceinline__ void rope_unit(const Args& a, int ru, int w0) {
     THREAD_IDS();
     const int row = ru * 64 + (tid >> 3), j = tid & 7, pos = row & (SEQ - 1);
-    bf16_t* PROJ = (bf16_t*)(a.ws + WS_PROJ);
-    const f32x2* cs = (const f32x2*)(a.ws + WS_ROPE) + pos * 8;
+    bf16_t* PROJ = (bf16_t*)(wsl(a.ws) + WS_PROJ);
+    const f32x2* cs = (const f32x2*)(wsl(a.ws) + WS_ROPE) + pos * 8;
     f32x2 t[8];
 #pragma unroll
     for (int i = 0; i < 8; ++i) t[i] = cs[i];
@@ -608,7 +624,7 @@
 __device__ __forceinline__ float max3f(float a, float b, float c) { float r; asm("v_max3_f32 %0, %1, %2, %3" : "=v"(r) : "v"(a), "v"(b), "v"(c)); return r; }
 template <int DV, bool FOX>
 __device__ __forceinline__ void attn_pass(f32x16 (&o)[DV / 32], float& l_out, const bf16_t* Qw, const bf16_t* Kb, const bf16_t* Vb, const float* F2,
-                                          int q0, unsigned char* lds) {
+                                          int q0, unsigned char* lds, int w0) {
     THREAD_IDS(); const int wid = wave;
     constexpr int KP = 144, VP = DV * 2 + 64, OFF_K = 0, OFF_V = 64 * KP, OFF_F = OFF_V + 64 * VP, STAGE = OFF_F + 256, NV = DV / 64;
     const int r32 = lane & 31, hi = lane >> 5;
@@ -638,15 +654,20 @@
     for (int t = 0; t < NT; ++t) {
         const unsigned char* sb = lds + (t & 1) * STAGE;
         if (t < my_nt) {
+            bf16x8 kf[8];
+#pragma unroll
+            for (int d0 = 0; d0 < 4; ++d0) { kf[2 * d0] = *(const bf16x8*)(sb + OFF_K + r32 * KP + d0 * 32 + hi * 16);
+                kf[2 * d0 + 1] = *(const bf16x8*)(sb + OFF_K + (32 + r32) * KP + d0 * 32 + hi * 16); }
+            const unsigned char* vb = sb + OFF_V + (4 * hi + ((lane & 15) >> 2)) * VP + (16 * ((lane >> 4) & 1) + 4 * (lane & 3)) * 2;
+            v4i16_t vs[2][DV / 32][2];
+#pragma unroll
+            for (int dvt = 0; dvt < DV / 32; ++dvt) { vs[0][dvt][0] = vtr(vb + dvt * 64); vs[0][dvt][1] = vtr(vb + 8 * VP + dvt * 64); }
+            __builtin_amdgcn_sched_barrier(0);
             f32x16 p0, p1;
 #pragma unroll
             for (int r = 0; r < 16; ++r) { p0[r] = 0.f; p1[r] = 0.f; }
 #pragma unroll
-            for (int d0 = 0; d0 < 4; ++d0) {
-                const bf16x8 k0 = *(const bf16x8*)(sb + OFF_K + r32 * KP + d0 * 32 + hi * 16);
-                const bf16x8 k1 = *(const bf16x8*)(sb + OFF_K + (32 + r32) * KP + d0 * 32 + hi * 16);
-                p0 = MFMA32(k0, qf[d0], p0); p1 = MFMA32(k1, qf[d0], p1);
-            }
+            for (int d0 = 0; d0 < 4; ++d0) { p0 = MFMA32(kf[2 * d0], qf[d0], p0); p1 = MFMA32(kf[2 * d0 + 1], qf[d0], p1); }
             if (FOX) {
                 const float* fk = (const float*)(sb + OFF_F);
 #pragma unroll
@@ -665,7 +686,7 @@
 #pragma unroll
             for (int r = 4; r < 16; r += 4) { ma = max3f(ma, p0[r], p0[r + 1]); mb = max3f(mb, p0[r + 2], p0[r + 3]); ma = max3f(ma, p1[r], p1[r + 1]); mb = max3f(mb, p1[r + 2], p1[r + 3]); }
             float mx = max3f(ma, mb, ma);
-            mx = max3f(mx, __shfl_xor(mx, 32), mx);
+            mx = max3f(mx, lx_xor(mx, 32, lane), mx);
             if (__any(mx > m)) {
                 const float mn = max3f(m, mx, mx), alpha = __builtin_amdgcn_exp2f(m - mn);
                 m = mn; l *= alpha;
@@ -684,35 +705,42 @@
               w.x = pk2(p0[8], p0[9]); w.y = pk2(p0[10], p0[11]); w.z = pk2(p0[12], p0[13]); w.w = pk2(p0[14], p0[15]); pf[1] = __builtin_bit_cast(bf16x8, w);
               w.x = pk2(p1[0], p1[1]); w.y = pk2(p1[2], p1[3]); w.z = pk2(p1[4], p1[5]); w.w = pk2(p1[6], p1[7]); pf[2] = __builtin_bit_cast(bf16x8, w);
               w.x = pk2(p1[8], p1[9]); w.y = pk2(p1[10], p1[11]); w.z = pk2(p1[12], p1[13]); w.w = pk2(p1[14], p1[15]); pf[3] = __builtin_bit_cast(bf16x8, w); }
-            const unsigned char* vb = sb + OFF_V + (4 * hi + ((lane & 15) >> 2)) * VP + (16 * ((lane >> 4) & 1) + 4 * (lane & 3)) * 2;
-#pragma unroll
-            for (int ks = 0; ks < 4; ++ks)
+            __builtin_amdgcn_sched_barrier(0);
+#pragma unroll
+            for (int ks = 0; ks < 4; ++ks) {
+                if (ks + 1 < 4) {
+#pragma unroll
+                    for (int dvt = 0; dvt < DV / 32; ++dvt) { vs[(ks + 1) & 1][dvt][0] = vtr(vb + 16 * (ks + 1) * VP + dvt * 64); vs[(ks + 1) & 1][dvt][1] = vtr(vb + (16 * (ks + 1) + 8) * VP + dvt * 64); }
+                    __builtin_amdgcn_sched_barrier(0);
+                }
 #pragma unroll
                 for (int dvt = 0; dvt < DV / 32; ++dvt) {
-                    const v4i16_t lo = vtr(vb + 16 * ks * VP + dvt * 64), h8 = vtr(vb + (16 * ks + 8) * VP + dvt * 64);
+                    const v4i16_t lo = vs[ks & 1][dvt][0], h8 = vs[ks & 1][dvt][1];
                     const bf16x8 vf = (bf16x8){lo[0], lo[1], lo[2], lo[3], h8[0], h8[1], h8[2], h8[3]};
                     o[dvt] = MFMA32(vf, pf[ks], o[dvt]);
                 }
+                __builtin_amdgcn_sched_barrier(0);
+            }
         }
         if (t + 1 < NT) { ATT_STORE(lds + ((t + 1) & 1) * STAGE); if (t + 2 < NT) ATT_LOAD(t + 2); }
         __syncthreads();
     }
 #undef ATT_LOAD
 #undef ATT_STORE
-    l_out = l + __shfl_xor(l, 32);
-}
-
-__device__ __forceinline__ void fox_unit(const Args& a, int bh, int qb, unsigned char* lds, bool dry = false) {
+    l_out = l + lx_xor(l, 32, lane);
+}
+
+__device__ __forceinline__ void fox_unit(const Args& a, int bh, int qb, unsigned char* lds, int w0, bool dry = false) {
     THREAD_IDS(); const int wid = wave;
     const int bl = bh >> 4, h = bh & 15, q0 = qb * 256, r32 = lane & 31, hi = lane >> 5;
-    bf16_t* PROJ = (bf16_t*)(a.ws + WS_PROJ);
+    bf16_t* PROJ = (bf16_t*)(wsl(a.ws) + WS_PROJ);
     const size_t rowb = (size_t)bl * SEQ;
     f32x16 o[2]; float l;
     attn_pass<64, true>(o, l, PROJ + (rowb + q0 + 32 * wid) * LDP + C_FQ + h * 64, PROJ + rowb * LDP + C_FK + h * 64, PROJ + rowb * LDP + C_FV + h * 64,
-                        (const float*)(a.ws + WS_F2) + (size_t)bh * SEQ, q0, lds);
+                        (const float*)(wsl(a.ws) + WS_F2) + (size_t)bh * SEQ, q0, lds, w0);
     const float inv = 1.0f / l;
     bf16_t* orow = PROJ + (rowb + q0 + 32 * wid + r32) * LDP;
-    bf16_t* owr = dry ? (bf16_t*)(a.ws + WS_M16) + (rowb + q0 + 32 * wid + r32) * 1024 : orow + C_FQ;
+    bf16_t* owr = dry ? (bf16_t*)(wsl(a.ws) + WS_M16) + (rowb + q0 + 32 * wid + r32) * 1024 : orow + C_FQ;
 #pragma unroll
     for (int dvt = 0; dvt < 2; ++dvt)
 #pragma unroll
@@ -721,21 +749,21 @@
             u32x2 w; w.x = pk2(o[dvt][4 * g4] * inv * bflo(gw.x), o[dvt][4 * g4 + 1] * inv * bfhi(gw.x)); w.y = pk2(o[dvt][4 * g4 + 2] * inv * bflo(gw.y), o[dvt][4 * g4 + 3] * inv * bfhi(gw.y));
             *(u32x2*)(owr + h * 64 + dv) = w; }
 }
-__device__ __forceinline__ void diff_unit(const Args& a, int layer, int bh, int qb, unsigned char* lds, bool dry = false) {
+__device__ __forceinline__ void diff_unit(const Args& a, int layer, int bh, int qb, unsigned char* lds, int w0, bool dry = false) {
     THREAD_IDS(); const int wid = wave;
     const int bl = bh >> 3, h = bh & 7, q0 = qb * 256, r32 = lane & 31, hi = lane >> 5;
-    bf16_t* PROJ = (bf16_t*)(a.ws + WS_PROJ);
+    bf16_t* PROJ = (bf16_t*)(wsl(a.ws) + WS_PROJ);
     const size_t rowb = (size_t)bl * SEQ;
-    const float lam = ((const float*)(a.ws + WS_LAM))[layer * 2], lami = ((const float*)(a.ws + WS_LAM))[layer * 2 + 1];
+    const float lam = ((const float*)(wsl(a.ws) + WS_LAM))[layer * 2], lami = ((const float*)(wsl(a.ws) + WS_LAM))[layer * 2 + 1];
     f32x16 o1[4]; float l1, l2;
-    float* scr = (float*)(a.ws + WS_M32) + ((size_t)((bh * 8 + qb) * 8 + wid) * 64 + lane) * 64;
-    attn_pass<128, false>(o1, l1, PROJ + (rowb + q0 + 32 * wid) * LDP + C_DQ + h * 128, PROJ + rowb * LDP + C_DK + h * 128, PROJ + rowb * LDP + C_DV + h * 128, nullptr, q0, lds);
+    float* scr = (float*)(wsl(a.ws) + WS_M32) + ((size_t)((bh * 8 + qb) * 8 + wid) * 64 + lane) * 64;
+    attn_pass<128, false>(o1, l1, PROJ + (rowb + q0 + 32 * wid) * LDP + C_DQ + h * 128, PROJ + rowb * LDP + C_DK + h * 128, PROJ + rowb * LDP + C_DV + h * 128, nullptr, q0, lds, w0);
     { const float inv = 1.0f / l1;
 #pragma unroll
       for (int i = 0; i < 4; ++i)
 #pragma unroll
           for (int r = 0; r < 16; r += 4) *(f32x4*)(scr + i * 16 + r) = (f32x4){o1[i][r] * inv, o1[i][r + 1] * inv, o1[i][r + 2] * inv, o1[i][r + 3] * inv}; }
-    attn_pass<128, false>(o1, l2, PROJ + (rowb + q0 + 32 * wid) * LDP + C_DQ + h * 128 + 64, PROJ + rowb * LDP + C_DK + h * 128 + 64, PROJ + rowb * LDP + C_DV + h * 128, nullptr, q0, lds);
+    attn_pass<128, false>(o1, l2, PROJ + (rowb + q0 + 32 * wid) * LDP + C_DQ + h * 128 + 64, PROJ + rowb * LDP + C_DK + h * 128 + 64, PROJ + rowb * LDP + C_DV + h * 128, nullptr, q0, lds, w0);
     const float sc2 = lam / l2; float ss = 0.f;
 #pragma unroll
     for (int i = 0; i < 4; ++i)
@@ -743,11 +771,11 @@
         for (int r = 0; r < 16; r += 4) { const f32x4 c1 = *(const f32x4*)(scr + i * 16 + r);
 #pragma unroll
             for (int k = 0; k < 4; ++k) { const float v = c1[k] - sc2 * o1[i][r + k]; o1[i][r + k] = v; ss += v * v; } }
-    ss += __shfl_xor(ss, 32);
+    ss += lx_xor(ss, 32, lane);
     const float rs = rsqrtf(ss * (1.0f / 128.0f) + EPS) * (1.0f - lami);
     bf16_t* orow = PROJ + (rowb + q0 + 32 * wid + r32) * LDP;
     const float* sw = a.in[11] + layer * 128;
-    bf16_t* owr = dry ? (bf16_t*)(a.ws + WS_M16) + (rowb + q0 + 32 * wid + r32) * 1024 : orow + C_DQ;
+    bf16_t* owr = dry ? (bf16_t*)(wsl(a.ws) + WS_M16) + (rowb + q0 + 32 * wid + r32) * 1024 : orow + C_DQ;
 #pragma unroll
     for (int dvt = 0; dvt < 4; ++dvt)
 #pragma unroll
@@ -797,10 +825,11 @@
     nloc = mine > 0u ? mine : 1u; nx = cnt > 0u ? cnt : 1u;
 }
 
-__device__ __forceinline__ void xcd_barrier(const XcdBarrier& b) {
+__device__ __forceinline__ bool is_thread0(int w0) { int lane; asm volatile("v_mbcnt_lo_u32_b32 %0, -1, 0\n\tv_mbcnt_hi_u32_b32 %0, -1, %0" : "=v"(lane)); return w0 == 0 && lane == 0; }
+__device__ __forceinline__ void xcd_barrier(const XcdBarrier& b, int w0) {
     asm volatile("s_waitcnt vmcnt(0)" ::: "memory");
     __syncthreads();
-    if (threadIdx.x == 0) {
+    if (is_thread0(w0)) {
         unsigned* bar = b.bar;
         __builtin_amdgcn_s_waitcnt(0);
         unsigned nloc = b.st[0], nx = b.st[1];
@@ -829,8 +858,9 @@
 __global__ void __launch_bounds__(NTHR, 2) hybrid_fwd(Args args) {
     extern __shared__ __attribute__((aligned(16))) unsigned char lds[];
     cg::grid_group grid = cg::this_grid();
-    unsigned char* ws = args.ws;
-    unsigned* CTR = (unsigned*)(ws + WS_CTR);
+    const int wave0 = __builtin_amdgcn_readfirstlane((int)threadIdx.x >> 6);
+#define ws (wsl(args.ws))
+#define CTR ((unsigned*)(ws + WS_CTR))
     LAS unsigned char* ldsl = (LAS unsigned char*)lds;
 
 #ifndef PHM
@@ -839,76 +869,78 @@
     { volatile LAS unsigned* st0 = (volatile LAS unsigned*)(ldsl + LDS_MISC + 64); if (threadIdx.x < 2) st0[threadIdx.x] = 0u; }
     if (blockIdx.x == 0) { unsigned* bw = (unsigned*)(ws + WS_BAR); for (int i = threadIdx.x; i < XCD_BAR_WORDS; i += NTHR) bw[i] = 0u; }
     __syncthreads();
-    p0_prologue(args, lds);
+    p0_prologue(args, lds, wave0);
     grid.sync();
     const XcdBarrier xbar = xcd_barrier_post((unsigned*)(ws + WS_BAR), (volatile LAS unsigned*)(ldsl + LDS_MISC + 64));
-#define GRID_SYNC() xcd_barrier(xbar)
+#define GRID_SYNC() xcd_barrier(xbar, wave0)
     for (int layer = 0; layer < 2; ++layer) {
         const float* xin = (layer == 0) ? args.in[0] : args.out;
-        if (PHM & 2) norm_rows<true>(xin, args.in[1] + layer * 1024, (bf16_t*)(ws + WS_H), nullptr);
+        if (PHM & 2) norm_rows<true>(xin, args.in[1] + layer * 1024, (bf16_t*)(ws + WS_H), nullptr, wave0);
         GRID_SYNC();
         for (int g = 0; g < NGRP; ++g) {
             const int pass = layer * NGRP + g;
             if (PHM & 4) { pg8::Gemm gm{(const bf16_t*)(ws + WS_H) + (size_t)g * TG * 1024, (const bf16_t*)(ws + WS_WIN) + (size_t)layer * NP * 1024, TG, NP, 1024, 1024};
-              pg8::StaticOrder S; S.init(TG, NP, (int)gridDim.x, (int)blockIdx.x);
-              pg8::EpiProj E{(bf16_t*)(ws + WS_PROJ), (float*)(ws + WS_SMALL), args.in[3] + layer * 16, args.in[6] + layer * 16};
-              pg8::gemm_phase<pg8::EpiProj, pg8::StaticOrder, true, true>(ldsl, gm, S, E); }
-            if (g > 0 && blockIdx.x >= 128) {
+              pg8::StaticOrder S; S.init(TG, NP, (int)gridDim.x, lbx());
+              pg8::EpiProj E{(bf16_t*)(ws + WS_PROJ), (float*)(ws + WS_SMALL), (const float*)(ws + WS_LAM) + 16 + layer * 32};
+              pg8::gemm_phase<pg8::EpiProj, pg8::StaticOrder, true, true>(ldsl, gm, S, E, wave0); }
+            if (g > 0 && lbx() >= 128) {
               pg8::Gemm gm{(const bf16_t*)(ws + WS_M16), (const bf16_t*)(ws + WS_WOUT) + (size_t)layer * 1024 * 1024, TG, 1024, 1024, 1024};
-              pg8::StaticOrder S; S.init(TG, 1024, (int)gridDim.x, (int)blockIdx.x - 128);
+              pg8::StaticOrder S; S.init(TG, 1024, (int)gridDim.x, lbx() - 128);
               pg8::EpiRes E{xin + (size_t)(g - 1) * TG * 1024, args.out + (size_t)(g - 1) * TG * 1024};
-              pg8::gemm_phase<pg8::EpiRes, pg8::StaticOrder, true, true>(ldsl, gm, S, E); }
+              pg8::gemm_phase<pg8::EpiRes, pg8::StaticOrder, true, true>(ldsl, gm, S, E, wave0); }
             GRID_SYNC();
 #ifndef EXPER
 #define EXPER 0
 #endif
             if (EXPER == 2) { pg8::Gemm gm{(const bf16_t*)(ws + WS_H) + (size_t)g * TG * 1024, (const bf16_t*)(ws + WS_WIN) + (size_t)layer * NP * 1024, TG, NP, 1024, 1024};
-              pg8::StaticOrder S; S.init(TG, NP, (int)gridDim.x, (int)blockIdx.x);
-              pg8::EpiProj E{(bf16_t*)(ws + WS_PROJ), (float*)(ws + WS_SMALL), args.in[3] + layer * 16, args.in[6] + layer * 16};
-              pg8::gemm_phase<pg8::EpiProj, pg8::StaticOrder, true, true>(ldsl, gm, S, E); GRID_SYNC(); }
+              pg8::StaticOrder S; S.init(TG, NP, (int)gridDim.x, lbx());
+              pg8::EpiProj E{(bf16_t*)(ws + WS_PROJ), (float*)(ws + WS_SMALL), (const float*)(ws + WS_LAM) + 16 + layer * 32};
+              pg8::gemm_phase<pg8::EpiProj, pg8::StaticOrder, true, true>(ldsl, gm, S, E, wave0); GRID_SYNC(); }
             if (EXPER == 3) { unsigned* ctr = CTR + (24 + pass) * 64;
-              for (;;) { const int u = next_unit(ctr, lds); if (u >= 512) break; ssd_states_unit(args, layer, u, lds); } GRID_SYNC(); }
+              for (;;) { const int u = next_unit(ctr, lds, wave0); if (u >= 512) break; ssd_states_unit(args, layer, u, lds, wave0); } GRID_SYNC(); }
             if (EXPER == 5) { for (int q = 0; q < 10; ++q) GRID_SYNC(); }
             { unsigned* ctr = CTR + (pass * 3 + 0) * 64;
-              for (;;) { const int u = next_unit(ctr, lds); if (u >= 648) break;
-                  if (u < 8) fcum_unit(args, u);
-                  else if (u < 136) rope_unit(args, u - 8);
-                  else ssd_states_unit(args, layer, u - 136, lds); } }
+              for (;;) { const int u = next_unit(ctr, lds, wave0); if (u >= 648) break;
+                  if (u < 8) fcum_unit(args, u, wave0);
+                  else if (u < 136) rope_unit(args, u - 8, wave0);
+                  else ssd_states_unit(args, layer, u - 136, lds, wave0); } }
             GRID_SYNC();
             if (EXPER == 1) { unsigned* ctr = CTR + (24 + pass) * 64;
-              for (;;) { const int u = next_unit(ctr, lds); if (u >= 768) break;
-                  if (u < 256) diff_unit(args, layer, u & 31, 7 - (u >> 5), lds, true);
-                  else { const int j = u - 256; fox_unit(args, j & 63, 7 - (j >> 6), lds, true); } } GRID_SYNC(); }
+              for (;;) { const int u = next_unit(ctr, lds, wave0); if (u >= 768) break;
+                  if (u < 256) diff_unit(args, layer, u & 31, 7 - (u >> 5), lds, wave0, true);
+                  else { const int j = u - 256; fox_unit(args, j & 63, 7 - (j >> 6), lds, wave0, true); } } GRID_SYNC(); }
             { unsigned* ctr = CTR + (pass * 3 + 1) * 64;
-              for (;;) { const int u = next_unit(ctr, lds); if (u >= 1024) break;
-                  if (u < 256) ssd_scan_unit(args, u);
-                  else if (u < 512) { const int j = u - 256; diff_unit(args, layer, j & 31, 7 - (j >> 5), lds); }
-                  else { const int j = u - 512; fox_unit(args, j & 63, 7 - (j >> 6), lds); } } }
+              for (;;) { const int u = next_unit(ctr, lds, wave0); if (u >= 1024) break;
+                  if (u < 256) ssd_scan_unit(args, u, wave0);
+                  else if (u < 512) { const int j = u - 256; diff_unit(args, layer, j & 31, 7 - (j >> 5), lds, wave0); }
+                  else { const int j = u - 512; fox_unit(args, j & 63, 7 - (j >> 6), lds, wave0); } } }
             GRID_SYNC();
             if (EXPER == 3) { unsigned* ctr = CTR + (32 + pass) * 64;
-              for (;;) { const int u = next_unit(ctr, lds); if (u >= 512) break; ssd_out_unit(args, layer, u, lds, true); } GRID_SYNC(); }
-            { const int n = (blockIdx.x < 128) ? 0 : 2;
+              for (;;) { const int u = next_unit(ctr, lds, wave0); if (u >= 512) break; ssd_out_unit(args, layer, u, lds, wave0, true); } GRID_SYNC(); }
+            { const int n = (lbx() < 128) ? 0 : 2;
               const int ycol = (n == 0) ? C_FQ : C_DQ;
               pg8::Gemm gm{(const bf16_t*)(ws + WS_PROJ) + ycol, (const bf16_t*)(ws + WS_WBR) + (size_t)(layer * 3 + n) * 1024 * 1024, TG, 1024, 1024, LDP};
-              pg8::StaticOrder S; S.init(TG, 1024, (int)gridDim.x, (int)(blockIdx.x & 127));
+              pg8::StaticOrder S; S.init(TG, 1024, (int)gridDim.x, lbx() & 127);
               pg8::EpiGate E{(const bf16_t*)(ws + WS_PROJ) + C_MG + n * 1024, (float*)(ws + WS_M32), (bf16_t*)(ws + WS_M16), n};
-              pg8::gemm_phase<pg8::EpiGate, pg8::StaticOrder, true, true>(ldsl, gm, S, E); }
+              pg8::gemm_phase<pg8::EpiGate, pg8::StaticOrder, true, true>(ldsl, gm, S, E, wave0); }
             { unsigned* ctr = CTR + (pass * 3 + 2) * 64;
-              for (;;) { const int u = next_unit(ctr, lds); if (u >= 512) break; ssd_out_unit(args, layer, u, lds); } }
+              for (;;) { const int u = next_unit(ctr, lds, wave0); if (u >= 512) break; ssd_out_unit(args, layer, u, lds, wave0); } }
             GRID_SYNC();
             { pg8::Gemm gm{(const bf16_t*)(ws + WS_PROJ) + C_SZ, (const bf16_t*)(ws + WS_WBR) + (size_t)(layer * 3 + 1) * 1024 * 1024, TG, 1024, 1024, LDP};
-              pg8::StaticOrder S; S.init(TG, 1024, (int)gridDim.x, (int)blockIdx.x);
+              pg8::StaticOrder S; S.init(TG, 1024, (int)gridDim.x, lbx());
               pg8::EpiGate E{(const bf16_t*)(ws + WS_PROJ) + C_MG + 1024, (float*)(ws + WS_M32), (bf16_t*)(ws + WS_M16), 1};
-              pg8::gemm_phase<pg8::EpiGate, pg8::StaticOrder, true, true>(ldsl, gm, S, E); }
+              pg8::gemm_phase<pg8::EpiGate, pg8::StaticOrder, true, true>(ldsl, gm, S, E, wave0); }
             GRID_SYNC();
         }
         { pg8::Gemm gm{(const bf16_t*)(ws + WS_M16), (const bf16_t*)(ws + WS_WOUT) + (size_t)layer * 1024 * 1024, TG, 1024, 1024, 1024};
-          pg8::StaticOrder S; S.init(TG, 1024, (int)gridDim.x, (int)blockIdx.x);
+          pg8::StaticOrder S; S.init(TG, 1024, (int)gridDim.x, lbx());
           pg8::EpiRes E{xin + (size_t)(NGRP - 1) * TG * 1024, args.out + (size_t)(NGRP - 1) * TG * 1024};
-          pg8::gemm_phase<pg8::EpiRes, pg8::StaticOrder, true, true>(ldsl, gm, S, E); }
+          pg8::gemm_phase<pg8::EpiRes, pg8::StaticOrder, true, true>(ldsl, gm, S, E, wave0); }
         GRID_SYNC();
     }
-    if (PHM & 4096) norm_rows<false>(args.out, args.in[14], nullptr, args.out);
+#undef ws
+#undef CTR
+    if (PHM & 4096) norm_rows<false>(args.out, args.in[14], nullptr, args.out, wave0);
 }
 
 extern "C" void kernel_launch(void* const* d_in, const int* in_sizes, int n_in, void* d_out, int out_size, void* d_ws, size_t ws_size, hipStream_t stream) {
```
